# Performance work log

Measured on AMD Instinct MI355X. Metric: run time of the kernel, lower is better.

The kernel has to match this reference:

```python
"""Hybrid diffusion / flow-matching trunk: DEPTH layers run for a context pass and a denoising step.

Each layer (the same weights serve both groups of requests):
  x += 1/2 * gate1 * SwiGLU_1(mod1(RMSNorm(x)))                  (macaron half-step 1)
  u  = mod2(RMSNorm(x)); z = u @ W_in                            (single combined input projection)
  branches on z: differential attention (4 heads), FNet 2-D DFT (4 channel groups),
                 bidirectional chunkwise mLSTM (4 heads)
  each branch -> D_MODEL, merged with per-channel sigmoid gates from u, then W_out
  x += gate2 * merged_out
  x += 1/2 * gate3 * SwiGLU_2(mod3(RMSNorm(x)))                  (macaron half-step 2)
Final RMSNorm. Modulation (shift, scale, gate) x3 = SiLU(cond) @ W_ada + b_ada, cond = c for latent
tokens and the learned vector c_ctx for context tokens.
Context tokens read only context tokens; latent tokens read cached context keys/values (one softmax
over context + latent keys) and seed each mLSTM direction from its cached final context state.

Inputs:
  x_prompt (BATCH, SEQ, D_MODEL)           context tokens of new requests
  x_sample (DEC_BATCH, DEC_SEQ, D_MODEL)   noisy latent tokens (grid rows = DEC_SEQ // GRID_W)
  cache_k  (DEC_BATCH, DEPTH, N_ATTN, PAST_LEN, 2*DH_ATTN)     context keys [k1|k2], no rotary
  cache_v  (DEC_BATCH, DEPTH, N_ATTN, PAST_LEN, 2*DH_ATTN)     context values
  state_C  (DEC_BATCH, DEPTH, 2, N_MLSTM, DH_MLSTM, DH_MLSTM)  final context mLSTM memory (fwd, bwd)
  state_n  (DEC_BATCH, DEPTH, 2, N_MLSTM, DH_MLSTM)            final context normaliser
  state_m  (DEC_BATCH, DEPTH, 2, N_MLSTM)                      final context stabiliser
  c        (DEC_BATCH, D_MODEL)            conditioning vectors of the denoising requests
  c_ctx    (D_MODEL,)                      learned context conditioning vector
  weights stacked with a leading DEPTH axis, plus g_final (D_MODEL,)
Output tuple:
  (y_prompt    (BATCH, SEQ, D_MODEL),
   y_sample    (DEC_BATCH, DEC_SEQ, D_MODEL),
   new_cache_k (BATCH, DEPTH, N_ATTN, SEQ, 2*DH_ATTN),
   new_cache_v (BATCH, DEPTH, N_ATTN, SEQ, 2*DH_ATTN),
   new_state_C (BATCH, DEPTH, 2, N_MLSTM, DH_MLSTM, DH_MLSTM),
   new_state_n (BATCH, DEPTH, 2, N_MLSTM, DH_MLSTM),
   new_state_m (BATCH, DEPTH, 2, N_MLSTM))
"""
import math
import jax
import jax.numpy as jnp
from jax import lax

D_MODEL = 1024
BATCH = 32
SEQ = 256
DEPTH = 2
DEC_BATCH = 4
DEC_SEQ = 1024
PAST_LEN = 256

GRID_W = 64
N_ATTN = 4
DH_ATTN = 64
W_ATTN = N_ATTN * 2 * DH_ATTN
N_FOUR = 4
DG_FOUR = 128
W_FOUR = N_FOUR * DG_FOUR
N_MLSTM = 4
DH_MLSTM = 128
W_MLSTM = N_MLSTM * DH_MLSTM
N_GATE = 4 * N_MLSTM
P_IN = 3 * W_ATTN + W_FOUR + 4 * W_MLSTM + N_GATE
SPLIT_AT = (W_ATTN, 2 * W_ATTN, 3 * W_ATTN, 3 * W_ATTN + W_FOUR,
            3 * W_ATTN + W_FOUR + W_MLSTM, 3 * W_ATTN + W_FOUR + 2 * W_MLSTM,
            3 * W_ATTN + W_FOUR + 3 * W_MLSTM, 3 * W_ATTN + W_FOUR + 4 * W_MLSTM)
N_BRANCH = 3
D_FF = 2816
N_MOD = 9
CHUNK = 64
Q_BLOCK = 128
ROPE_BASE = 10000.0
ROPE_AXIS_PAIRS = DH_ATTN // 4
ATTN_SCALE = DH_ATTN ** -0.5
MLSTM_K_SCALE = DH_MLSTM ** -0.5
EPS = 1e-6


def rms_norm(x, g):
    xf = x.astype(jnp.float32)
    y = xf * lax.rsqrt(jnp.mean(xf * xf, axis=-1, keepdims=True) + EPS)
    return (y * g.astype(jnp.float32)).astype(x.dtype)


def modulate(x, shift, scale):
    return x * (1 + scale[:, None, :]) + shift[:, None, :]


def adaln(cvec, w, b):
    m = jax.nn.silu(cvec) @ w + b
    return jnp.split(m, N_MOD, axis=-1)


def swiglu(u, w_in, w_out):
    a, g = jnp.split(u @ w_in, 2, axis=-1)
    return (jax.nn.silu(a) * g) @ w_out


def grid_rope(n_tok):
    rows = n_tok // GRID_W
    row = jnp.repeat(jnp.arange(rows, dtype=jnp.float32), GRID_W)
    col = (jnp.arange(n_tok) % GRID_W).astype(jnp.float32)
    inv = ROPE_BASE ** (-jnp.arange(ROPE_AXIS_PAIRS, dtype=jnp.float32) / ROPE_AXIS_PAIRS)
    ang = jnp.concatenate([row[:, None] * inv, col[:, None] * inv], axis=-1)
    return jnp.cos(ang), jnp.sin(ang)


def apply_rope(x, cos, sin):
    B, H, T, _ = x.shape
    xm = x.reshape(B, H, T, 2, DH_ATTN)
    c = cos[:, None, :].astype(x.dtype)
    s = sin[:, None, :].astype(x.dtype)
    half = DH_ATTN // 2
    x1, x2 = xm[..., :half], xm[..., half:]
    out = jnp.concatenate([x1 * c - x2 * s, x1 * s + x2 * c], axis=-1)
    return out.reshape(B, H, T, 2 * DH_ATTN)


def diff_lambda(lam_p, lam_init):
    lp = lam_p.astype(jnp.float32)
    return jnp.exp(jnp.sum(lp[0] * lp[1])) - jnp.exp(jnp.sum(lp[2] * lp[3])) + lam_init


def diff_attention(q, k, v, lam, lam_init, g_sub):
    B, H, Tq, _ = q.shape
    nb = Tq // Q_BLOCK
    k1, k2 = k[..., :DH_ATTN], k[..., DH_ATTN:]

    def block(qb):
        s1 = jnp.einsum('bhqd,bhkd->bhqk', qb[..., :DH_ATTN], k1).astype(jnp.float32) * ATTN_SCALE
        s2 = jnp.einsum('bhqd,bhkd->bhqk', qb[..., DH_ATTN:], k2).astype(jnp.float32) * ATTN_SCALE
        p = jax.nn.softmax(s1, axis=-1) - lam * jax.nn.softmax(s2, axis=-1)
        return jnp.einsum('bhqk,bhkd->bhqd', p.astype(v.dtype), v)

    qs = jnp.moveaxis(q.reshape(B, H, nb, Q_BLOCK, 2 * DH_ATTN), 2, 0)
    o = lax.map(block, qs)
    o = jnp.moveaxis(o, 0, 2).reshape(B, H, Tq, 2 * DH_ATTN)
    return rms_norm(o, g_sub) * (1.0 - lam_init)


def fourier_mix(z):
    B, T, _ = z.shape
    zg = z.reshape(B, T, N_FOUR, DG_FOUR).astype(jnp.float32)
    f = jnp.fft.fft2(zg, axes=(1, 3), norm='ortho').real
    return f.reshape(B, T, W_FOUR).astype(z.dtype)


def mlstm_scan(q, k, v, ig, lf, C0, n0, m0):
    B, H, T, D = q.shape
    nc = T // CHUNK

    def chunks(a):
        return jnp.moveaxis(a.reshape((B, H, nc, CHUNK) + a.shape[3:]), 2, 0)

    lower = jnp.tril(jnp.ones((CHUNK, CHUNK), dtype=bool))

    def step(carry, xs):
        C, n, m = carry
        qc, kc, vc, ic, fc = xs
        b = jnp.cumsum(fc, axis=-1)
        logw = jnp.where(lower, b[..., :, None] - b[..., None, :] + ic[..., None, :], -jnp.inf)
        prev = b + m[..., None]
        m_t = jnp.maximum(prev, jnp.max(logw, axis=-1))
        w = jnp.exp(logw - m_t[..., None])
        sp = jnp.exp(prev - m_t)
        s = jnp.einsum('bhtd,bhsd->bhts', qc, kc) * w
        num = sp[..., None] * jnp.einsum('bhvk,bhtk->bhtv', C, qc) + jnp.einsum('bhts,bhsv->bhtv', s, vc)
        den = sp * jnp.einsum('bhk,bhtk->bht', n, qc) + jnp.sum(s, axis=-1)
        h = num / jnp.maximum(jnp.abs(den), jnp.exp(-m_t))[..., None]
        m_new = m_t[..., -1]
        wl = jnp.exp(b[..., -1:] - b + ic - m_new[..., None])
        decay = jnp.exp(b[..., -1] + m - m_new)
        C_new = decay[..., None, None] * C + jnp.einsum('bhs,bhsv,bhsk->bhvk', wl, vc, kc)
        n_new = decay[..., None] * n + jnp.einsum('bhs,bhsk->bhk', wl, kc)
        return (C_new, n_new, m_new), h

    (C1, n1, m1), hs = lax.scan(step, (C0, n0, m0),
                                (chunks(q), chunks(k), chunks(v), chunks(ig), chunks(lf)))
    return jnp.moveaxis(hs, 0, 2).reshape(B, H, T, D), (C1, n1, m1)


def mlstm_bidirectional(q, k, v, ig_f, lf_f, ig_b, lf_b, C0, n0, m0):
    h_f, (Cf, nf, mf) = mlstm_scan(q, k, v, ig_f, lf_f, C0[:, 0], n0[:, 0], m0[:, 0])

    def rev(a):
        return jnp.flip(a, axis=2)

    h_b, (Cb, nb, mb) = mlstm_scan(rev(q), rev(k), rev(v), rev(ig_b), rev(lf_b),
                                   C0[:, 1], n0[:, 1], m0[:, 1])
    return h_f + rev(h_b), (jnp.stack([Cf, Cb], axis=1), jnp.stack([nf, nb], axis=1),
                            jnp.stack([mf, mb], axis=1))


def token_mixer(u, lp, lam_init, ctx):
    B, T, _ = u.shape
    z = u @ lp['w_in']
    za_q, za_k, za_v, zf, zm_q, zm_k, zm_v, zm_o, zg = jnp.split(z, SPLIT_AT, axis=-1)

    def attn_heads(a):
        return a.reshape(B, T, N_ATTN, 2 * DH_ATTN).transpose(0, 2, 1, 3)

    q, k, v = attn_heads(za_q), attn_heads(za_k), attn_heads(za_v)
    if ctx is None:
        q_use, k_use, v_use = q, k, v
    else:
        k_ctx, v_ctx, C0, n0, m0 = ctx
        cos, sin = grid_rope(T)
        q_use = apply_rope(q, cos, sin)
        k_use = jnp.concatenate([k_ctx.astype(k.dtype), apply_rope(k, cos, sin)], axis=2)
        v_use = jnp.concatenate([v_ctx.astype(v.dtype), v], axis=2)
    lam = diff_lambda(lp['attn_lambda'], lam_init)
    a_out = diff_attention(q_use, k_use, v_use, lam, lam_init, lp['g_attn_sub'])
    a_out = a_out.transpose(0, 2, 1, 3).reshape(B, T, W_ATTN)

    f_out = fourier_mix(zf)

    def mlstm_heads(a):
        return a.reshape(B, T, N_MLSTM, DH_MLSTM).transpose(0, 2, 1, 3).astype(jnp.float32)

    mq, mk, mv = mlstm_heads(zm_q), mlstm_heads(zm_k) * MLSTM_K_SCALE, mlstm_heads(zm_v)
    gates = (zg + lp['b_mgate']).astype(jnp.float32).reshape(B, T, 4, N_MLSTM).transpose(2, 0, 3, 1)
    ig_f, lf_f = gates[0], jax.nn.log_sigmoid(gates[1])
    ig_b, lf_b = gates[2], jax.nn.log_sigmoid(gates[3])
    if ctx is None:
        C0 = jnp.zeros((B, 2, N_MLSTM, DH_MLSTM, DH_MLSTM), jnp.float32)
        n0 = jnp.zeros((B, 2, N_MLSTM, DH_MLSTM), jnp.float32)
        m0 = jnp.zeros((B, 2, N_MLSTM), jnp.float32)
    h, (C1, n1, m1) = mlstm_bidirectional(mq, mk, mv, ig_f, lf_f, ig_b, lf_b,
                                          C0.astype(jnp.float32), n0.astype(jnp.float32),
                                          m0.astype(jnp.float32))
    h = rms_norm(h, lp['g_mlstm']).transpose(0, 2, 1, 3).reshape(B, T, W_MLSTM).astype(u.dtype)
    m_out = h * jax.nn.sigmoid(zm_o)

    gb = jax.nn.sigmoid(u @ lp['w_branch_gate']).reshape(B, T, N_BRANCH, D_MODEL)
    merged = (gb[:, :, 0] * (a_out @ lp['w_br_attn'])
              + gb[:, :, 1] * (f_out @ lp['w_br_four'])
              + gb[:, :, 2] * (m_out @ lp['w_br_mlstm']))
    out = merged @ lp['w_out']
    if ctx is None:
        dt = u.dtype
        return out, (k, v, C1.astype(dt), n1.astype(dt), m1.astype(dt))
    return out, None


def trunk_layer(x, mods, lp, lam_init, ctx):
    sh1, sc1, gt1, sh2, sc2, gt2, sh3, sc3, gt3 = mods
    g = lp['g_norm']
    u = modulate(rms_norm(x, g[0]), sh1, sc1)
    x = x + 0.5 * gt1[:, None, :] * swiglu(u, lp['w_ffn1_in'], lp['w_ffn1_out'])
    u = modulate(rms_norm(x, g[1]), sh2, sc2)
    y, ctx_out = token_mixer(u, lp, lam_init, ctx)
    x = x + gt2[:, None, :] * y
    u = modulate(rms_norm(x, g[2]), sh3, sc3)
    x = x + 0.5 * gt3[:, None, :] * swiglu(u, lp['w_ffn2_in'], lp['w_ffn2_out'])
    return x, ctx_out


def setup_inputs(seed: int = 0) -> dict:
    key = jax.random.key(seed)
    ks = jax.random.split(key, 32)
    D = D_MODEL

    def nrm(k, shape, scale):
        return scale * jax.random.normal(k, shape, jnp.float32)

    is_forget = jnp.array([False, True, False, True])
    b_in_gate = nrm(ks[16], (DEPTH, 4, N_MLSTM), 0.1)
    b_fg_gate = 3.0 + 3.0 * jax.random.uniform(ks[17], (DEPTH, 4, N_MLSTM), jnp.float32)
    b_mgate = jnp.where(is_forget[None, :, None], b_fg_gate, b_in_gate).reshape(DEPTH, N_GATE)
    return {
        'x_prompt': nrm(ks[0], (BATCH, SEQ, D), 1.0),
        'x_sample': nrm(ks[1], (DEC_BATCH, DEC_SEQ, D), 1.0),
        'cache_k': nrm(ks[2], (DEC_BATCH, DEPTH, N_ATTN, PAST_LEN, 2 * DH_ATTN), 1.0),
        'cache_v': nrm(ks[3], (DEC_BATCH, DEPTH, N_ATTN, PAST_LEN, 2 * DH_ATTN), 1.0),
        'state_C': nrm(ks[4], (DEC_BATCH, DEPTH, 2, N_MLSTM, DH_MLSTM, DH_MLSTM), 0.3),
        'state_n': nrm(ks[5], (DEC_BATCH, DEPTH, 2, N_MLSTM, DH_MLSTM), 0.3),
        'state_m': nrm(ks[6], (DEC_BATCH, DEPTH, 2, N_MLSTM), 1.0),
        'c': nrm(ks[7], (DEC_BATCH, D), 1.0),
        'c_ctx': nrm(ks[8], (D,), 1.0),
        'w_ada': nrm(ks[9], (DEPTH, D, N_MOD * D), 0.5 * D ** -0.5),
        'b_ada': nrm(ks[10], (DEPTH, N_MOD * D), 0.02),
        'g_norm': 1.0 + nrm(ks[11], (DEPTH, 3, D), 0.02),
        'w_ffn1_in': nrm(ks[12], (DEPTH, D, 2 * D_FF), D ** -0.5),
        'w_ffn1_out': nrm(ks[13], (DEPTH, D_FF, D), D_FF ** -0.5),
        'w_ffn2_in': nrm(ks[14], (DEPTH, D, 2 * D_FF), D ** -0.5),
        'w_ffn2_out': nrm(ks[15], (DEPTH, D_FF, D), D_FF ** -0.5),
        'w_in': nrm(ks[18], (DEPTH, D, P_IN), D ** -0.5),
        'b_mgate': b_mgate,
        'attn_lambda': nrm(ks[19], (DEPTH, 4, DH_ATTN), 0.1),
        'g_attn_sub': 1.0 + nrm(ks[20], (DEPTH, 2 * DH_ATTN), 0.02),
        'g_mlstm': 1.0 + nrm(ks[21], (DEPTH, DH_MLSTM), 0.02),
        'w_branch_gate': nrm(ks[22], (DEPTH, D, N_BRANCH * D), D ** -0.5),
        'w_br_attn': nrm(ks[23], (DEPTH, W_ATTN, D), W_ATTN ** -0.5),
        'w_br_four': nrm(ks[24], (DEPTH, W_FOUR, D), W_FOUR ** -0.5),
        'w_br_mlstm': nrm(ks[25], (DEPTH, W_MLSTM, D), W_MLSTM ** -0.5),
        'w_out': nrm(ks[26], (DEPTH, D, D), D ** -0.5),
        'g_final': 1.0 + nrm(ks[27], (D,), 0.02),
    }


def reference(x_prompt, x_sample, cache_k, cache_v, state_C, state_n, state_m, c, c_ctx,
              w_ada, b_ada, g_norm, w_ffn1_in, w_ffn1_out, w_ffn2_in, w_ffn2_out, w_in, b_mgate,
              attn_lambda, g_attn_sub, g_mlstm, w_branch_gate, w_br_attn, w_br_four, w_br_mlstm,
              w_out, g_final):
    hp = x_prompt
    hs = x_sample
    ks_l, vs_l, Cs_l, ns_l, ms_l = [], [], [], [], []
    for l in range(DEPTH):
        lam_init = 0.8 - 0.6 * math.exp(-0.3 * l)
        lp = {
            'g_norm': g_norm[l], 'w_ffn1_in': w_ffn1_in[l], 'w_ffn1_out': w_ffn1_out[l],
            'w_ffn2_in': w_ffn2_in[l], 'w_ffn2_out': w_ffn2_out[l], 'w_in': w_in[l],
            'b_mgate': b_mgate[l], 'attn_lambda': attn_lambda[l], 'g_attn_sub': g_attn_sub[l],
            'g_mlstm': g_mlstm[l], 'w_branch_gate': w_branch_gate[l], 'w_br_attn': w_br_attn[l],
            'w_br_four': w_br_four[l], 'w_br_mlstm': w_br_mlstm[l], 'w_out': w_out[l],
        }
        mods_ctx = adaln(c_ctx[None, :], w_ada[l], b_ada[l])
        mods_lat = adaln(c, w_ada[l], b_ada[l])
        hp, (k_l, v_l, C_l, n_l, m_l) = trunk_layer(hp, mods_ctx, lp, lam_init, None)
        ctx_l = (cache_k[:, l], cache_v[:, l], state_C[:, l], state_n[:, l], state_m[:, l])
        hs, _ = trunk_layer(hs, mods_lat, lp, lam_init, ctx_l)
        ks_l.append(k_l)
        vs_l.append(v_l)
        Cs_l.append(C_l)
        ns_l.append(n_l)
        ms_l.append(m_l)
    y_prompt = rms_norm(hp, g_final)
    y_sample = rms_norm(hs, g_final)
    new_cache_k = jnp.stack(ks_l, axis=1)
    new_cache_v = jnp.stack(vs_l, axis=1)
    new_state_C = jnp.stack(Cs_l, axis=1)
    new_state_n = jnp.stack(ns_l, axis=1)
    new_state_m = jnp.stack(ms_l, axis=1)
    return (y_prompt, y_sample, new_cache_k, new_cache_v, new_state_C, new_state_n, new_state_m)
```

## Files before the change

kernel.hip:

```cpp
#include <hip/hip_runtime.h>
#include <hip/hip_cooperative_groups.h>
#include <cstdio>
namespace cg = cooperative_groups;

typedef unsigned short u16;
typedef short bf16x8 __attribute__((ext_vector_type(8)));
typedef short bf16x4 __attribute__((ext_vector_type(4)));
typedef float f32x4 __attribute__((ext_vector_type(4)));
#define LAS __attribute__((address_space(3)))

constexpr int D = 1024, NTOK = 12288, NCTX = 8192, DFF = 2816, PIN = 4112, NBIG = 7680, ZLD = 3584, GBLD = 3072;
constexpr int LDS_BYTES = 131072;
#ifndef PROBE
#define PROBE 0
#endif
constexpr float EPS = 1e-6f;
constexpr size_t O_Y = 0, O_CK = 12582912, O_CV = 20971520, O_SC = 29360128, O_SN = 37748736, O_SM = 37814272;

struct Params {
  const float *x_prompt, *x_sample, *cache_k, *cache_v, *state_C, *state_n, *state_m, *c, *c_ctx, *w_ada, *b_ada, *g_norm,
      *w_ffn1_in, *w_ffn1_out, *w_ffn2_in, *w_ffn2_out, *w_in, *b_mgate, *attn_lambda, *g_attn_sub, *g_mlstm, *w_branch_gate,
      *w_br_attn, *w_br_four, *w_br_mlstm, *w_out, *g_final;
  float* out;
  u16 *wt_ffn1_in, *wt_ffn1_out, *wt_ffn2_in, *wt_ffn2_out, *wt_big, *wt_br, *wt_out;
  u16 *u, *zA, *gb, *Yt, *brin, *hdir, *cs1024, *cs256;
  float *mods, *gate, *rope, *lam;
  unsigned* ctr;
};

typedef float f32x2_ __attribute__((ext_vector_type(2)));
typedef __bf16 bf16v2_ __attribute__((ext_vector_type(2)));
__device__ __forceinline__ unsigned cvt_pk_bf16(float lo, float hi) { f32x2_ v = {lo, hi}; bf16v2_ r = __builtin_convertvector(v, bf16v2_); return __builtin_bit_cast(unsigned, r); }
__device__ __forceinline__ u16 f2bf(float f) { return (u16)cvt_pk_bf16(f, 0.f); }
typedef unsigned u32x4 __attribute__((ext_vector_type(4)));
typedef unsigned u32x2 __attribute__((ext_vector_type(2)));
__device__ __forceinline__ float bf2f(u16 h) { return __uint_as_float(((unsigned)h) << 16); }
__device__ __forceinline__ int tid_opaque() { int t = threadIdx.x; asm volatile("" : "+v"(t)); return t; }
__device__ __forceinline__ float sigmoidf_(float x) { return __builtin_amdgcn_rcpf(1.f + __builtin_amdgcn_exp2f(-1.4426950408889634f * x)); }
__device__ __forceinline__ int cond_of(int row) { return row < NCTX ? 0 : 1 + ((row - NCTX) >> 10); }
__device__ __forceinline__ float lam_init_of(int l) { return l == 0 ? 0.2f : (0.8f - 0.6f * 0.74081822068f); }


#define XB_TMO      128
#define XB_XCNT(j)  (256  + 64 * (j))
#define XB_XSUB(j)  (1280 + 64 * (j))
#define XB_XGEN(j)  (2304 + 64 * (j))
#define XB_TOP      3328
#define XB_TOPGEN   3392
#define XCD_BAR_WORDS 3456
#define XB_CTR      3520
#define BAR_TOTAL_WORDS 3584
#define XB_SPIN_CAP (1u << 18)
__device__ __forceinline__ unsigned xb_ld(unsigned* p)              { return __hip_atomic_load(p, __ATOMIC_RELAXED, __HIP_MEMORY_SCOPE_AGENT); }
__device__ __forceinline__ unsigned xb_add(unsigned* p, unsigned v) { return __hip_atomic_fetch_add(p, v, __ATOMIC_RELAXED, __HIP_MEMORY_SCOPE_AGENT); }
__device__ __forceinline__ unsigned xb_xcc_id() { return (unsigned)__builtin_amdgcn_s_getreg((3 << 11) | 20) & 0xFu; }
#define XB_SPIN(cond, bar) do { unsigned _sp = 0; while (cond) { __builtin_amdgcn_s_sleep(1); \
    if ((++_sp & 255u) == 0u) { if (xb_ld(&(bar)[XB_TMO])) break; if (_sp > XB_SPIN_CAP) { atomicAdd(&(bar)[XB_TMO], 1u); break; } } } } while (0)
struct XcdBarrier { unsigned* bar; unsigned x; volatile LAS unsigned* st; };
__device__ __forceinline__ XcdBarrier xcd_barrier_post(unsigned* bar, volatile LAS unsigned* st) {
  XcdBarrier b; b.bar = bar; b.x = xb_xcc_id(); b.st = st;
  if (threadIdx.x == 0) (void)xb_add(&bar[XB_XCNT(b.x)], 1u);
  return b;
}
__device__ __forceinline__ void xcd_barrier_complete(unsigned* bar, unsigned x, unsigned& nloc, unsigned& nx) {
  const unsigned G = gridDim.x * gridDim.y * gridDim.z;
  unsigned sum, cnt, mine, sp = 0u;
  for (;;) {
    sum = 0u; cnt = 0u; mine = 0u;
#pragma unroll
    for (unsigned j = 0; j < 16; ++j) { const unsigned c = xb_ld(&bar[XB_XCNT(j)]); sum += c; cnt += (c > 0u) ? 1u : 0u; mine = (j == x) ? c : mine; }
    if (sum == G) break;
    __builtin_amdgcn_s_sleep(1);
    if ((++sp & 255u) == 0u) { if (xb_ld(&bar[XB_TMO])) break; if (sp > XB_SPIN_CAP) { atomicAdd(&bar[XB_TMO], 1u); break; } }
  }
  nloc = mine > 0u ? mine : 1u; nx = cnt > 0u ? cnt : 1u;
}
__device__ __forceinline__ void xcd_barrier(const XcdBarrier& b) {
  asm volatile("s_waitcnt vmcnt(0)" ::: "memory");
  __syncthreads();
  if (threadIdx.x == 0) {
    unsigned* bar = b.bar;
    __builtin_amdgcn_s_waitcnt(0);
    unsigned nloc = b.st[0], nx = b.st[1];
    if (nloc == 0u) { xcd_barrier_complete(bar, b.x, nloc, nx); b.st[0] = nloc; b.st[1] = nx; }
    const unsigned old = xb_add(&bar[XB_XSUB(b.x)], 1u);
    const unsigned gen = old / nloc;
    if (old + 1u == (gen + 1u) * nloc) {
      __builtin_amdgcn_fence(__ATOMIC_RELEASE, "agent");
      asm volatile("s_waitcnt vmcnt(0)" ::: "memory");
      const unsigned og = xb_add(&bar[XB_TOP], 1u);
      const unsigned tg = og / nx;
      if (og + 1u == (tg + 1u) * nx) xb_add(&bar[XB_TOPGEN], 1u);
      else XB_SPIN(xb_ld(&bar[XB_TOPGEN]) == tg, bar);
      __builtin_amdgcn_fence(__ATOMIC_ACQUIRE, "agent");
      xb_add(&bar[XB_XGEN(b.x)], 1u);
      asm volatile("s_waitcnt vmcnt(0)" ::: "memory");
    } else {
      XB_SPIN(xb_ld(&bar[XB_XGEN(b.x)]) == gen, bar);
      __builtin_amdgcn_fence(__ATOMIC_ACQUIRE, "agent");
      asm volatile("s_waitcnt vmcnt(0)" ::: "memory");
    }
  }
  __syncthreads();
}

constexpr int BM = 256, BK = 64, HALF = 128, HTB = HALF * BK * 2;
__device__ __forceinline__ int lds_byte(int r, int c) { const int st = (r >> 4) * 2 + (c >> 5), rr = r & 15, cc = c & 31, ob = rr * 64 + cc * 2; return st * 1024 + (ob ^ (((ob >> 9) & 1) << 5)); }
__device__ __forceinline__ void stage_rc(int b, int& R, int& C) { const int st = b / 1024, sb = b % 1024, swz = sb ^ (((sb >> 9) & 1) << 5); R = (st >> 1) * 16 + swz / 64; C = (st & 1) * 32 + (swz % 64) / 2; }
__device__ __forceinline__ int perm32(int rho) { const int n = rho >> 4, i = rho & 15; return 8 * (i >> 2) + 4 * n + (i & 3); }

struct GUnit { const char* A; const char* B; int pm, pn, aux; };

__device__ __forceinline__ bool tile_order(int L, int nM, int nN, int& pm, int& pn) {
  const int nwg = nM * nN; if (L >= nwg) return false;
  int wgid = L; { const int q = nwg / 8, r = nwg % 8, xcd = wgid % 8, off = wgid / 8; wgid = (xcd < r ? xcd * (q + 1) : r * (q + 1) + (xcd - r) * q) + off; }
  const int nig = 8 * nN, gid = wgid / nig, fm = gid * 8, gsz = (nM - fm) < 8 ? (nM - fm) : 8;
  pm = fm + ((wgid % nig) % gsz); pn = (wgid % nig) / gsz; return true;
}

template <class Sched, class Epi>
__device__ __forceinline__ void gemm_phase(LAS unsigned char* lds, const int lda, const int ldb, const int K, const Sched& S, const Epi& E) {
  const int tid = tid_opaque(), wid = __builtin_amdgcn_readfirstlane(tid >> 6), lane = tid & 63, wr = wid >> 2, wc = wid & 3, fr = lane & 15, fq = lane >> 4;
  const int nt = K / BK;
  unsigned voffA[2], voffB[2];
#pragma unroll
  for (int i = 0; i < 2; ++i) { int R, C; stage_rc(tid * 16 + i * 8192, R, C); const int Rb = (R & ~31) + perm32(R & 31);
    voffA[i] = (unsigned)(R * lda + C) * 2u; voffB[i] = (unsigned)(Rb * ldb + C) * 2u; }
  const size_t kstep = (size_t)(BK * 2);
  const size_t hstepA = (size_t)HALF * lda * 2, hstepB = (size_t)HALF * ldb * 2;
  const unsigned ldsw = (unsigned)wid * 1024u;
  const int aoff = lds_byte(wr * 64 + fr, fq * 8), boff = lds_byte(wc * 32 + fr, fq * 8);
#define PG8_SA(b, h) (((b) * 2 + (h)) * HTB)
#define PG8_SB(b, h) ((4 + (b) * 2 + (h)) * HTB)
#define PG8_STAGE(bufoff, gbase, voff) do { _Pragma("unroll") for (int _i = 0; _i < 2; ++_i) \
    __builtin_amdgcn_global_load_lds((const unsigned*)((const char*)(gbase) + (voff)[_i]), (LAS unsigned*)(lds + (bufoff) + ldsw + _i * 8192), 16, 0, 0); } while (0)
#define PG8_LDA(dst, b, h) do { _Pragma("unroll") for (int m = 0; m < 4; ++m) _Pragma("unroll") for (int k = 0; k < 2; ++k) dst[m][k] = *(const LAS bf16x8*)(lds + PG8_SA(b, h) + aoff + m * 2048 + k * 1024); } while (0)
#define PG8_LDB(dst, b, h) do { _Pragma("unroll") for (int n = 0; n < 2; ++n) _Pragma("unroll") for (int k = 0; k < 2; ++k) dst[n][k] = *(const LAS bf16x8*)(lds + PG8_SB(b, h) + boff + n * 2048 + k * 1024); } while (0)
#define PG8_MMA(ai, bj, At, Bt) do { __builtin_amdgcn_s_setprio(1); _Pragma("unroll") for (int m = 0; m < 4; ++m) _Pragma("unroll") for (int n = 0; n < 2; ++n) _Pragma("unroll") for (int k = 0; k < 2; ++k) \
    acc[ai][bj][m][n] = __builtin_amdgcn_mfma_f32_16x16x32_bf16(Bt[n][k], At[m][k], acc[ai][bj][m][n], 0, 0, 0); __builtin_amdgcn_s_setprio(0); } while (0)
#define PG8_WAIT_V(n) asm volatile("s_waitcnt vmcnt(" #n ")" ::: "memory")
#define PG8_WAIT_L(n) asm volatile("s_waitcnt lgkmcnt(" #n ")" ::: "memory")
#define PG8_BAR __builtin_amdgcn_s_barrier()
#define PG8_SCHED __builtin_amdgcn_sched_barrier(0)
  GUnit cur, nxt; int ui = 0;
  if (!S.next(0, cur)) return;
  f32x4 acc[2][2][4][2];
#pragma unroll
  for (int a = 0; a < 2; ++a)
#pragma unroll
    for (int b = 0; b < 2; ++b)
#pragma unroll
      for (int m = 0; m < 4; ++m)
#pragma unroll
        for (int n = 0; n < 2; ++n) acc[a][b][m][n] = (f32x4){0.f, 0.f, 0.f, 0.f};
  bf16x8 At[4][2], B0[2][2], B1[2][2];
  const char* cA = cur.A; const char* cB = cur.B;
  PG8_STAGE(PG8_SB(0, 0), cB, voffB); PG8_STAGE(PG8_SA(0, 0), cA, voffA); PG8_STAGE(PG8_SB(0, 1), cB + hstepB, voffB); PG8_STAGE(PG8_SA(0, 1), cA + hstepA, voffA);
  if (wr == 1) PG8_BAR;
  PG8_WAIT_V(4); PG8_BAR;
  PG8_STAGE(PG8_SB(1, 0), cB + kstep, voffB); PG8_STAGE(PG8_SA(1, 0), cA + kstep, voffA); PG8_STAGE(PG8_SB(1, 1), cB + hstepB + kstep, voffB);
  PG8_WAIT_V(6); PG8_BAR;
  for (;;) {
    const bool has_next = S.next(ui + 1, nxt);
    const char* nA = has_next ? nxt.A : cA; const char* nB = has_next ? nxt.B : cB;
    for (int t = 0; t < nt; t += 2) {
      const bool last = (t == nt - 2);
      const char* a1 = cA + (size_t)(t + 1) * kstep;
      const char* a2 = last ? nA : cA + (size_t)(t + 2) * kstep; const char* b2 = last ? nB : cB + (size_t)(t + 2) * kstep;
      const char* a3 = a2 + kstep; const char* b3 = b2 + kstep;
      PG8_LDB(B0, 0, 0); PG8_SCHED; PG8_LDA(At, 0, 0); PG8_STAGE(PG8_SA(1, 1), a1 + hstepA, voffA);
      PG8_WAIT_L(8); PG8_BAR; PG8_WAIT_L(0); PG8_MMA(0, 0, At, B0); PG8_BAR; PG8_SCHED;
      PG8_LDB(B1, 0, 1); PG8_STAGE(PG8_SB(0, 0), b2, voffB);
      PG8_BAR; PG8_WAIT_L(0); PG8_MMA(0, 1, At, B1); PG8_BAR;
      PG8_LDA(At, 0, 1); PG8_STAGE(PG8_SA(0, 0), a2, voffA);
      PG8_BAR; PG8_WAIT_L(0); PG8_MMA(1, 0, At, B0); PG8_BAR; PG8_SCHED;
      PG8_STAGE(PG8_SB(0, 1), b2 + hstepB, voffB);
      PG8_WAIT_V(6); PG8_BAR; PG8_MMA(1, 1, At, B1); PG8_BAR;
      PG8_LDB(B0, 1, 0); PG8_SCHED; PG8_LDA(At, 1, 0); PG8_STAGE(PG8_SA(0, 1), a2 + hstepA, voffA);
      PG8_WAIT_L(8); PG8_BAR; PG8_WAIT_L(0); PG8_MMA(0, 0, At, B0); PG8_BAR; PG8_SCHED;
      PG8_LDB(B1, 1, 1); PG8_STAGE(PG8_SB(1, 0), b3, voffB);
      PG8_BAR; PG8_WAIT_L(0); PG8_MMA(0, 1, At, B1); PG8_BAR;
      PG8_LDA(At, 1, 1); PG8_STAGE(PG8_SA(1, 0), a3, voffA);
      PG8_BAR; PG8_WAIT_L(0); PG8_MMA(1, 0, At, B0); PG8_BAR; PG8_SCHED;
      PG8_STAGE(PG8_SB(1, 1), b3 + hstepB, voffB);
      PG8_WAIT_V(6); PG8_BAR; PG8_MMA(1, 1, At, B1); PG8_BAR;
    }
    E(acc, cur, wr, wc, fr, fq);
    if (!has_next) break;
#pragma unroll
    for (int a = 0; a < 2; ++a)
#pragma unroll
      for (int b = 0; b < 2; ++b)
#pragma unroll
        for (int m = 0; m < 4; ++m)
#pragma unroll
          for (int n = 0; n < 2; ++n) acc[a][b][m][n] = (f32x4){0.f, 0.f, 0.f, 0.f};
    cur = nxt; cA = nA; cB = nB; ++ui;
  }
  PG8_WAIT_V(0);
  if (wr == 0) PG8_BAR;
  PG8_BAR;
#undef PG8_SA
#undef PG8_SB
#undef PG8_STAGE
#undef PG8_LDA
#undef PG8_LDB
#undef PG8_MMA
#undef PG8_WAIT_V
#undef PG8_WAIT_L
#undef PG8_BAR
#undef PG8_SCHED
}

struct TileSched {
  const u16* A; const u16* B; int lda, ldb, nM, nN, G, c;
  __device__ __forceinline__ bool next(int i, GUnit& u) const {
    int pm, pn; if (!tile_order(i * G + c, nM, nN, pm, pn)) return false;
    u.pm = pm; u.pn = pn; u.aux = 0; u.A = (const char*)(A + (size_t)pm * BM * lda); u.B = (const char*)(B + (size_t)pn * BM * ldb); return true;
  }
};
struct BranchSched {
  const u16* brin; const u16* wbr; int G, c;
  __device__ __forceinline__ bool next(int i, GUnit& u) const {
    int pm, pn; const int ti = i / 3, br = i - ti * 3; if (!tile_order(ti * G + c, 48, 4, pm, pn)) return false;
    u.pm = pm; u.pn = pn; u.aux = br; u.A = (const char*)(brin + (size_t)br * NTOK * 512 + (size_t)pm * BM * 512); u.B = (const char*)(wbr + (size_t)br * D * 512 + (size_t)pn * BM * 512); return true;
  }
};
struct OneSched { GUnit u; __device__ __forceinline__ bool next(int i, GUnit& o) const { if (i != 0) return false; o = u; return true; } };

__device__ __forceinline__ bf16x8 pack8(const f32x4& a, const f32x4& b) {
  u32x4 o; o[0] = cvt_pk_bf16(a[0], a[1]); o[1] = cvt_pk_bf16(a[2], a[3]); o[2] = cvt_pk_bf16(b[0], b[1]); o[3] = cvt_pk_bf16(b[2], b[3]); return __builtin_bit_cast(bf16x8, o);
}
__device__ __forceinline__ bf16x4 pack4(float a, float b, float c, float d) { u32x2 o; o[0] = cvt_pk_bf16(a, b); o[1] = cvt_pk_bf16(c, d); return __builtin_bit_cast(bf16x4, o); }

struct EpiSwiglu {
  u16* h;
  __device__ __forceinline__ void operator()(const f32x4 (&acc)[2][2][4][2], const GUnit& u, int wr, int wc, int fr, int fq) const {
    const int row0 = u.pm * BM + wr * 64 + fr, col0 = u.pn * 128 + wc * 32 + fq * 8;
#pragma unroll
    for (int ai = 0; ai < 2; ++ai)
#pragma unroll
      for (int m = 0; m < 4; ++m) {
        f32x4 r[2];
#pragma unroll
        for (int n = 0; n < 2; ++n)
#pragma unroll
          for (int j = 0; j < 4; ++j) { const float a = acc[ai][0][m][n][j], g = acc[ai][1][m][n][j]; r[n][j] = a * sigmoidf_(a) * g; }
        *(bf16x8*)(h + (size_t)(row0 + ai * HALF + m * 16) * DFF + col0) = pack8(r[0], r[1]);
      }
  }
};
struct EpiResid {
  float* x; const float* gatev; float coef;
  __device__ __forceinline__ void operator()(const f32x4 (&acc)[2][2][4][2], const GUnit& u, int wr, int wc, int fr, int fq) const {
    const int row0 = u.pm * BM + wr * 64 + fr, col0 = u.pn * BM + wc * 32 + fq * 8;
    const float* gp = gatev + cond_of(u.pm * BM) * 9216 + col0;
    f32x4 g[2][2];
#pragma unroll
    for (int bj = 0; bj < 2; ++bj)
#pragma unroll
      for (int n = 0; n < 2; ++n) g[bj][n] = coef * *(const f32x4*)(gp + bj * HALF + n * 4);
#pragma unroll
    for (int ai = 0; ai < 2; ++ai)
#pragma unroll
      for (int mp = 0; mp < 2; ++mp) {
        f32x4 xv[2][2][2];
#pragma unroll
        for (int mm = 0; mm < 2; ++mm)
#pragma unroll
          for (int bj = 0; bj < 2; ++bj)
#pragma unroll
            for (int n = 0; n < 2; ++n) xv[mm][bj][n] = *(const f32x4*)(x + (size_t)(row0 + ai * HALF + (mp * 2 + mm) * 16) * D + col0 + bj * HALF + n * 4);
#pragma unroll
        for (int mm = 0; mm < 2; ++mm)
#pragma unroll
          for (int bj = 0; bj < 2; ++bj)
#pragma unroll
            for (int n = 0; n < 2; ++n) *(f32x4*)(x + (size_t)(row0 + ai * HALF + (mp * 2 + mm) * 16) * D + col0 + bj * HALF + n * 4) = xv[mm][bj][n] + g[bj][n] * acc[ai][bj][mp * 2 + mm][n];
      }
  }
};
struct EpiBig {
  u16 *zA, *gb, *Yt; float* out; int l;
  __device__ __forceinline__ void operator()(const f32x4 (&acc)[2][2][4][2], const GUnit& u, int wr, int wc, int fr, int fq) const {
    const int row0 = u.pm * BM + wr * 64 + fr; const int pn = u.pn; const int colw = wc * 32 + fq * 8;
#pragma unroll
    for (int ai = 0; ai < 2; ++ai)
#pragma unroll
      for (int m = 0; m < 4; ++m) {
        const int row = row0 + ai * HALF + m * 16;
#pragma unroll
        for (int bj = 0; bj < 2; ++bj) {
          const int c = pn * BM + bj * HALF + colw;
          f32x4 v0 = acc[ai][bj][m][0], v1 = acc[ai][bj][m][1];
          if (pn < 6) {
            *(bf16x8*)(zA + (size_t)row * ZLD + c) = pack8(v0, v1);
            if (pn >= 2 && row < NCTX) {
              const int cc = (c - 512) & 511, hh = cc >> 7, d = cc & 127, b = row >> 8, t = row & 255;
              float* o = out + (pn < 4 ? O_CK : O_CV) + ((((size_t)(b * 2 + l) * 4 + hh) * 256 + t) * 128 + d);
              *(f32x4*)o = v0; *(f32x4*)(o + 4) = v1;
            }
          } else if (pn < 10) {
            const int cp = c - 1536, g = cp >> 8, j = cp & 255, cs = j >> 7, np = j & 127;
            u16* base;
            if (row < NCTX) { const int b = row >> 8, t = row & 255; base = Yt + (size_t)b * 512 * 512 + (size_t)(g * 128 + np) * 512 + cs * 256 + t;
#pragma unroll
              for (int q = 0; q < 4; ++q) { base[(size_t)q * 512] = f2bf(v0[q]); base[(size_t)(q + 4) * 512] = f2bf(v1[q]); }
            } else { const int rr = row - NCTX, b = rr >> 10, t = rr & 1023; base = Yt + (size_t)32 * 512 * 512 + (size_t)b * 512 * 2048 + (size_t)(g * 128 + np) * 2048 + cs * 1024 + t;
#pragma unroll
              for (int q = 0; q < 4; ++q) { base[(size_t)q * 2048] = f2bf(v0[q]); base[(size_t)(q + 4) * 2048] = f2bf(v1[q]); }
            }
          } else if (pn < 18) {
            if (pn == 12 || pn == 13) { v0 *= 0.08838834764831845f; v1 *= 0.08838834764831845f; }
            if (pn >= 16) {
#pragma unroll
              for (int q = 0; q < 4; ++q) { v0[q] = sigmoidf_(v0[q]); v1[q] = sigmoidf_(v1[q]); }
            }
            *(bf16x8*)(zA + (size_t)row * ZLD + (c - 1024)) = pack8(v0, v1);
          } else {
#pragma unroll
            for (int q = 0; q < 4; ++q) { v0[q] = sigmoidf_(v0[q]); v1[q] = sigmoidf_(v1[q]); }
            *(bf16x8*)(gb + (size_t)row * GBLD + (c - 4608)) = pack8(v0, v1);
          }
        }
      }
  }
};
struct EpiBranch {
  float* tmp; const u16* gb; u16* merged;
  __device__ __forceinline__ void operator()(const f32x4 (&acc)[2][2][4][2], const GUnit& u, int wr, int wc, int fr, int fq) const {
    const int row0 = u.pm * BM + wr * 64 + fr, col0 = u.pn * BM + wc * 32 + fq * 8; const int br = u.aux;
#pragma unroll
    for (int ai = 0; ai < 2; ++ai)
#pragma unroll
      for (int m = 0; m < 4; ++m) {
        const int row = row0 + ai * HALF + m * 16;
        bf16x8 g8[2]; f32x4 tv[2][2];
#pragma unroll
        for (int bj = 0; bj < 2; ++bj) { const int c = col0 + bj * HALF;
          g8[bj] = *(const bf16x8*)(gb + (size_t)row * GBLD + br * D + c);
          if (br > 0) { const float* tp = tmp + (size_t)row * D + c; tv[bj][0] = *(const f32x4*)tp; tv[bj][1] = *(const f32x4*)(tp + 4); } }
#pragma unroll
        for (int bj = 0; bj < 2; ++bj) { const int c = col0 + bj * HALF;
          f32x4 r0, r1;
#pragma unroll
          for (int q = 0; q < 4; ++q) { r0[q] = bf2f((u16)g8[bj][q]) * acc[ai][bj][m][0][q]; r1[q] = bf2f((u16)g8[bj][q + 4]) * acc[ai][bj][m][1][q]; }
          if (br > 0) { r0 += tv[bj][0]; r1 += tv[bj][1]; }
          float* tp = tmp + (size_t)row * D + c;
          if (br < 2) { *(f32x4*)tp = r0; *(f32x4*)(tp + 4) = r1; }
          else *(bf16x8*)(merged + (size_t)row * D + c) = pack8(r0, r1); }
      }
  }
};
struct EpiFour {
  u16* fo; float scale;
  __device__ __forceinline__ void operator()(const f32x4 (&acc)[2][2][4][2], const GUnit& u, int wr, int wc, int fr, int fq) const {
    const int row0 = u.pm + wr * 64 + fr, col0 = u.pn * BM + wc * 32 + fq * 8;
#pragma unroll
    for (int ai = 0; ai < 2; ++ai)
#pragma unroll
      for (int m = 0; m < 4; ++m)
#pragma unroll
        for (int bj = 0; bj < 2; ++bj)
          *(bf16x8*)(fo + (size_t)(row0 + ai * HALF + m * 16) * 512 + col0 + bj * HALF) = pack8(acc[ai][bj][m][0] * scale, acc[ai][bj][m][1] * scale);
  }
};

struct TrJob { const float* src; u16* dst; int lds_, ldd, k0, ns0, nd0, mode; };
__device__ __forceinline__ void tr_decode(const Params& p, int l, int j, TrJob& t) {
  t.mode = 0;
  if (j < 352 || (j >= 528 && j < 880)) { const bool second = j >= 528; const int q = second ? j - 528 : j; const int kt = q / 22, nb = q % 22;
    t.src = (second ? p.w_ffn2_in : p.w_ffn1_in) + (size_t)l * D * 2 * DFF; t.dst = second ? p.wt_ffn2_in : p.wt_ffn1_in; t.lds_ = 2 * DFF; t.ldd = D; t.k0 = kt * 64; t.ns0 = nb * 256; t.nd0 = 0; t.mode = 1; }
  else if (j < 528 || (j >= 880 && j < 1056)) { const bool second = j >= 880; const int q = second ? j - 880 : j - 352; const int kt = q >> 2, nb = q & 3;
    t.src = (second ? p.w_ffn2_out : p.w_ffn1_out) + (size_t)l * DFF * D; t.dst = second ? p.wt_ffn2_out : p.wt_ffn1_out; t.lds_ = D; t.ldd = DFF; t.k0 = kt * 64; t.ns0 = nb * 256; t.nd0 = t.ns0; }
  else if (j < 1280) { const int q = j - 1056, kt = q / 14, nb = q % 14; t.src = p.w_in + (size_t)l * D * PIN; t.dst = p.wt_big; t.lds_ = PIN; t.ldd = D; t.k0 = kt * 64;
    if (nb < 6) { t.ns0 = nb * 256; t.nd0 = t.ns0; } else { t.ns0 = 2048 + (nb - 6) * 256; t.nd0 = t.ns0 + 512; } }
  else if (j < 1472) { const int q = j - 1280, kt = q / 12, nb = q % 12; t.src = p.w_branch_gate + (size_t)l * D * 3 * D; t.dst = p.wt_big; t.lds_ = 3 * D; t.ldd = D; t.k0 = kt * 64; t.ns0 = nb * 256; t.nd0 = 4608 + t.ns0; }
  else if (j < 1568) { const int q = j - 1472, br = q >> 5, jj = q & 31, kt = jj >> 2, nb = jj & 3;
    t.src = (br == 0 ? p.w_br_attn : br == 1 ? p.w_br_four : p.w_br_mlstm) + (size_t)l * 512 * D; t.dst = p.wt_br + (size_t)br * D * 512; t.lds_ = D; t.ldd = 512; t.k0 = kt * 64; t.ns0 = nb * 256; t.nd0 = t.ns0; }
  else { const int q = j - 1568, kt = q >> 2, nb = q & 3; t.src = p.w_out + (size_t)l * D * D; t.dst = p.wt_out; t.lds_ = D; t.ldd = D; t.k0 = kt * 64; t.ns0 = nb * 256; t.nd0 = t.ns0; }
}
__device__ __forceinline__ void tr_load(const TrJob& t, int tid, f32x4 (&r)[8]) {
#pragma unroll
  for (int i = 0; i < 8; ++i) { const int idx = tid + i * 512, kk = idx >> 6, c4 = idx & 63; r[i] = *(const f32x4*)(t.src + (size_t)(t.k0 + kk) * t.lds_ + t.ns0 + c4 * 4); }
}

__device__ void wf_job(const Params& p, int l, int job, LAS float* sm) {
  const int tid = tid_opaque();
  const int g = job >> 5, kb = (job >> 1) & 15, jh = job & 1; LAS float* W = sm; LAS float* ct = sm + 64 * 129;
  __syncthreads();
  for (int i = tid; i < 64 * 32; i += 512) { const int kk = i >> 5, c4 = i & 31;
    const float4 v = *(const float4*)(p.w_in + ((size_t)l * D + kb * 64 + kk) * PIN + 1536 + g * 128 + c4 * 4);
    LAS float* s = W + kk * 129 + c4 * 4; s[0] = v.x; s[1] = v.y; s[2] = v.z; s[3] = v.w; }
  if (tid < 128) ct[tid] = cospif((float)tid / 64.f);
  __syncthreads();
  const int kk = tid & 63, jg = tid >> 6; float a[16];
#pragma unroll
  for (int q = 0; q < 16; ++q) a[q] = 0.f;
  const int jbase = jh * 128 + jg * 16;
  for (int c = 0; c < 128; ++c) { const float w = W[kk * 129 + c];
#pragma unroll
    for (int q = 0; q < 16; ++q) { const int j = jbase + q; const int idx = jh ? ((c * (j - 128) - 32) & 127) : ((c * j) & 127); a[q] += w * ct[idx]; } }
#pragma unroll
  for (int q = 0; q < 16; ++q) p.wt_big[(size_t)(1536 + g * 256 + jbase + q) * D + kb * 64 + kk] = f2bf(a[q]);
}

__device__ void mods_job(const Params& p, int job, LAS float* sm) {
  const int tid = tid_opaque();
  const int l = job / 72, cb = job % 72; LAS float* sc = sm; LAS float* part = sm + 5 * 1024;
  __syncthreads();
  for (int i = tid; i < 5 * 1024; i += 512) { const int ci = i >> 10, k = i & 1023; const float v = ci == 0 ? p.c_ctx[k] : p.c[(ci - 1) * D + k]; sc[i] = v * sigmoidf_(v); }
  __syncthreads();
  const int cg4 = tid & 31, kp = tid >> 5; f32x4 a[5];
#pragma unroll
  for (int ci = 0; ci < 5; ++ci) a[ci] = (f32x4){0.f, 0.f, 0.f, 0.f};
  const float* wp = p.w_ada + ((size_t)l * D + kp * 64) * 9216 + cb * 128 + cg4 * 4;
#pragma unroll 8
  for (int k = 0; k < 64; ++k) { const f32x4 w = *(const f32x4*)(wp + (size_t)k * 9216);
#pragma unroll
    for (int ci = 0; ci < 5; ++ci) a[ci] += sc[ci * 1024 + kp * 64 + k] * w; }
#pragma unroll
  for (int ci = 0; ci < 5; ++ci)
#pragma unroll
    for (int q = 0; q < 4; ++q) part[(kp * 5 + ci) * 128 + cg4 * 4 + q] = a[ci][q];
  __syncthreads();
  for (int o = tid; o < 640; o += 512) { const int ci = o >> 7, cc = o & 127; float s = p.b_ada[(size_t)l * 9216 + cb * 128 + cc];
    for (int q = 0; q < 16; ++q) s += part[(q * 5 + ci) * 128 + cc];
    p.mods[((size_t)l * 5 + ci) * 9216 + cb * 128 + cc] = s; }
}

__device__ void prep_seg(const Params& p, int l, int seg, LAS unsigned char* lds) {
  const int tid = tid_opaque(); LAS float* sm = (LAS float*)lds; LAS int* s_job = (LAS int*)(lds + 131072 - 16);
  const int qi = 8 + l * 2 + seg;
  const int npre = seg ? 128 : (l == 0 ? 144 : 0), trofs = seg ? 528 : 0, ntr = seg ? 1104 : 528;
  const int trbase = npre, njobs = npre + ntr;
  int job;
  for (;;) {
    __syncthreads();
    if (tid == 0) *s_job = (int)atomicAdd(p.ctr + XB_CTR + qi, 1u);
    __syncthreads();
    job = *s_job;
    if (job >= trbase) break;
    if (seg) wf_job(p, l, job, sm); else mods_job(p, job, sm);
  }
  if (job >= njobs) return;
  f32x4 r[8]; TrJob t;
  tr_decode(p, l, job - trbase + trofs, t); tr_load(t, tid, r);
  for (;;) {
    __syncthreads();
#pragma unroll
    for (int i = 0; i < 8; ++i) { const int idx = tid + i * 512, kk = idx >> 6, c4 = idx & 63; LAS float* s = sm + kk * 257 + c4 * 4; s[0] = r[i][0]; s[1] = r[i][1]; s[2] = r[i][2]; s[3] = r[i][3]; }
    if (tid == 0) *s_job = (int)atomicAdd(p.ctr + XB_CTR + qi, 1u);
    __syncthreads();
    const int nextjob = *s_job; const TrJob cur = t;
    if (nextjob < njobs) { tr_decode(p, l, nextjob - trbase + trofs, t); tr_load(t, tid, r); }
#pragma unroll
    for (int i = 0; i < 4; ++i) { const int unit = tid + i * 512, nn = unit >> 3, ch = unit & 7; bf16x8 o;
#pragma unroll
      for (int q = 0; q < 8; ++q) o[q] = (short)f2bf(sm[(ch * 8 + q) * 257 + nn]);
      int drow;
      if (cur.mode == 1) { const int col = cur.ns0 + nn, isg = col >= DFF, hid = col - isg * DFF; drow = (hid >> 7) * 256 + isg * 128 + (hid & 127); } else drow = cur.nd0 + nn;
      *(bf16x8*)(cur.dst + (size_t)drow * cur.ldd + cur.k0 + ch * 8) = o; }
    if (nextjob >= njobs) break;
  }
}

__device__ void phase0(const Params& p, LAS unsigned char* lds) {
  const int tid = tid_opaque(); const int G = gridDim.x;
  if (blockIdx.x == 0 && tid >= 64 && tid < 66) { const int l = tid - 64; const float* lp = p.attn_lambda + l * 256; float s1 = 0.f, s2 = 0.f;
    for (int i = 0; i < 64; ++i) { s1 += lp[i] * lp[64 + i]; s2 += lp[128 + i] * lp[192 + i]; }
    p.lam[l] = expf(s1) - expf(s2) + lam_init_of(l); }
  const int gtid = blockIdx.x * 512 + tid, gn = G * 512;
  for (int i = gtid; i < 1024 * 2048; i += gn) { const int tp = i >> 11, col = i & 2047, t = col & 1023, s = col >> 10; const int r = (t * tp) & 1023; const float x = (float)r / 512.f;
    p.cs1024[i] = f2bf(s ? -sinpif(x) : cospif(x)); }
  for (int i = gtid; i < 256 * 512; i += gn) { const int tp = i >> 9, col = i & 511, t = col & 255, s = col >> 8; const int r = (t * tp) & 255; const float x = (float)r / 128.f;
    p.cs256[i] = f2bf(s ? -sinpif(x) : cospif(x)); }
  for (int i = gtid; i < 1024 * 32; i += gn) { const int t = i >> 5, pp = i & 31; const float pos = pp < 16 ? (float)(t >> 6) : (float)(t & 63);
    const float inv = powf(10000.f, -(float)(pp & 15) / 16.f); float s, c; sincosf(pos * inv, &s, &c); p.rope[2 * i] = c; p.rope[2 * i + 1] = s; }
  for (int i = gtid; i < NTOK * D / 4; i += gn) { const float4 v = (i < NCTX * D / 4) ? ((const float4*)p.x_prompt)[i] : ((const float4*)p.x_sample)[i - NCTX * D / 4]; ((float4*)p.out)[i] = v; }
}

__device__ __forceinline__ float wave_sum(float v) {
#pragma unroll
  for (int o = 32; o >= 1; o >>= 1) v += __shfl_xor(v, o);
  return v;
}
__device__ void norm_phase(const Params& p, int l, int which, LAS unsigned char* lds) {
  const int tid = tid_opaque(), wid = tid >> 6, lane = tid & 63; const bool gates = which == 1;
  LAS float* Wg = (LAS float*)lds; LAS float* ur = Wg + 16384 + wid * 1024;
  if (gates) { __syncthreads();
    for (int i = tid; i < 4096; i += 512) { const int k = i >> 2, q = i & 3; const float4 v = *(const float4*)(p.w_in + ((size_t)l * D + k) * PIN + 4096 + q * 4);
      LAS float* s = Wg + k * 16 + q * 4; s[0] = v.x; s[1] = v.y; s[2] = v.z; s[3] = v.w; }
    __syncthreads(); }
  float* X = p.out;
  f32x4 v[4], vn[4];
  { const int rg0 = blockIdx.x; if (rg0 < NTOK / 8) { const float* xr = X + (size_t)(rg0 * 8 + wid) * D;
#pragma unroll
      for (int i = 0; i < 4; ++i) v[i] = *(const f32x4*)(xr + i * 256 + lane * 4); } }
  for (int rg = blockIdx.x; rg < NTOK / 8; rg += gridDim.x) {
    const int row = rg * 8 + wid; float* xr = X + (size_t)row * D;
    const int rgn = rg + gridDim.x;
    if (rgn < NTOK / 8) { const float* xn = X + (size_t)(rgn * 8 + wid) * D;
#pragma unroll
      for (int i = 0; i < 4; ++i) vn[i] = *(const f32x4*)(xn + i * 256 + lane * 4); }
    float ss = 0.f;
#pragma unroll
    for (int i = 0; i < 4; ++i) ss += v[i][0] * v[i][0] + v[i][1] * v[i][1] + v[i][2] * v[i][2] + v[i][3] * v[i][3];
    ss = wave_sum(ss); const float rstd = rsqrtf(ss * (1.f / 1024.f) + EPS);
    if (which == 3) {
#pragma unroll
      for (int i = 0; i < 4; ++i) { const f32x4 g = *(const f32x4*)(p.g_final + i * 256 + lane * 4); *(f32x4*)(xr + i * 256 + lane * 4) = v[i] * rstd * g; }
    } else {
      const float* md = p.mods + ((size_t)l * 5 + cond_of(row)) * 9216 + which * 3 * 1024; const float* gn = p.g_norm + ((size_t)l * 3 + which) * D;
#pragma unroll
      for (int i = 0; i < 4; ++i) { const int c = i * 256 + lane * 4; const f32x4 g = *(const f32x4*)(gn + c), sh = *(const f32x4*)(md + c), sc = *(const f32x4*)(md + 1024 + c);
        v[i] = v[i] * rstd * g * (1.f + sc) + sh;
        *(bf16x4*)(p.u + (size_t)row * D + c) = pack4(v[i][0], v[i][1], v[i][2], v[i][3]); }
      if (gates) {
        __syncthreads();
#pragma unroll
        for (int i = 0; i < 4; ++i) { LAS float* s = ur + i * 256 + lane * 4; s[0] = v[i][0]; s[1] = v[i][1]; s[2] = v[i][2]; s[3] = v[i][3]; }
        __syncthreads();
        const int j = lane & 15, kp = lane >> 4; float a = 0.f;
#pragma unroll 8
        for (int kk = 0; kk < 256; ++kk) a += ur[kk * 4 + kp] * Wg[(kk * 4 + kp) * 16 + j];
        a += __shfl_xor(a, 16); a += __shfl_xor(a, 32);
        if (lane < 16) { a += p.b_mgate[l * 16 + j]; if ((j >> 2) & 1) a = fminf(a, 0.f) - log1pf(__expf(-fabsf(a))); p.gate[(size_t)row * 16 + j] = a; }
      }
    }
#pragma unroll
    for (int i = 0; i < 4; ++i) v[i] = vn[i];
  }
}

__device__ void attn_item(const Params& p, int l, int item, LAS unsigned char* lds) {
  const int tid = tid_opaque(), wid = tid >> 6, lane = tid & 63, fr = lane & 15, fq = lane >> 4;
  const bool lat = item < 128; int b, h, qb, seqbase, nkt;
  if (lat) { b = item >> 5; h = (item >> 3) & 3; qb = item & 7; seqbase = NCTX + b * 1024; nkt = 20; }
  else { const int i2 = item - 128; b = i2 >> 3; h = (i2 >> 1) & 3; qb = i2 & 1; seqbase = b * 256; nkt = 4; }
  LAS unsigned char* Ks = lds; LAS unsigned char* VT = lds + 64 * 272;
  const float2* rope = (const float2*)p.rope;
  const int qtok = qb * 128 + wid * 16 + fr;
  bf16x8 Qf[2][2];
  { const u16* qp = p.zA + (size_t)(seqbase + qtok) * ZLD + h * 128;
#pragma unroll
    for (int i = 0; i < 2; ++i)
#pragma unroll
      for (int kk = 0; kk < 2; ++kk) Qf[i][kk] = *(const bf16x8*)(qp + i * 64 + kk * 32 + fq * 8);
    if (lat) {
#pragma unroll
      for (int j = 0; j < 8; ++j) { const float2 cs = rope[qtok * 32 + fq * 8 + j];
#pragma unroll
        for (int i = 0; i < 2; ++i) { const float x1 = bf2f((u16)Qf[i][0][j]), x2 = bf2f((u16)Qf[i][1][j]);
          Qf[i][0][j] = (short)f2bf(x1 * cs.x - x2 * cs.y); Qf[i][1][j] = (short)f2bf(x1 * cs.y + x2 * cs.x); } }
    }
  }
  f32x4 O[2][8];
#pragma unroll
  for (int i = 0; i < 2; ++i)
#pragma unroll
    for (int d = 0; d < 8; ++d) O[i][d] = (f32x4){0.f, 0.f, 0.f, 0.f};
  float mrun[2] = {-1e30f, -1e30f}, lrun[2] = {0.f, 0.f};
  const float sc = 0.125f * 1.4426950408889634f;
  const int skey = tid >> 3, ssub = tid & 7, smap = ssub >> 2, spg = ssub & 3, sd1 = smap * 64 + spg * 8;
  f32x4 kraw[4], vraw[4]; float2 rcs[8];
#define ATT_ISSUE(kt_) do { const int kt__ = (kt_); const int gk = kt__ * 64 + skey, gkv = kt__ * 64 + lane; \
    if (lat && kt__ < 4) { const float* kp = p.cache_k + ((((size_t)(b * 2 + l) * 4 + h) * 256 + gk) * 128) + sd1; \
      kraw[0] = *(const f32x4*)kp; kraw[1] = *(const f32x4*)(kp + 4); kraw[2] = *(const f32x4*)(kp + 32); kraw[3] = *(const f32x4*)(kp + 36); \
      const float* vp = p.cache_v + ((((size_t)(b * 2 + l) * 4 + h) * 256 + gkv) * 128) + wid * 16; \
      vraw[0] = *(const f32x4*)vp; vraw[1] = *(const f32x4*)(vp + 4); vraw[2] = *(const f32x4*)(vp + 8); vraw[3] = *(const f32x4*)(vp + 12); \
    } else { const int tok = lat ? gk - 256 : gk, tokv = lat ? gkv - 256 : gkv; const u16* kp = p.zA + (size_t)(seqbase + tok) * ZLD + 512 + h * 128 + sd1; \
      kraw[0] = *(const f32x4*)kp; kraw[1] = *(const f32x4*)(kp + 32); \
      const u16* vp = p.zA + (size_t)(seqbase + tokv) * ZLD + 1024 + h * 128 + wid * 16; vraw[0] = *(const f32x4*)vp; vraw[1] = *(const f32x4*)(vp + 8); \
      if (lat) { _Pragma("unroll") for (int j = 0; j < 8; ++j) rcs[j] = rope[tok * 32 + spg * 8 + j]; } } } while (0)
  ATT_ISSUE(0);
  for (int kt = 0; kt < nkt; ++kt) {
    __syncthreads();
    { float x1[8], x2[8];
      if (lat && kt < 4) {
#pragma unroll
        for (int j = 0; j < 4; ++j) { x1[j] = kraw[0][j]; x1[j + 4] = kraw[1][j]; x2[j] = kraw[2][j]; x2[j + 4] = kraw[3][j]; }
      } else { const bf16x8 a = __builtin_bit_cast(bf16x8, kraw[0]), bb = __builtin_bit_cast(bf16x8, kraw[1]);
#pragma unroll
        for (int j = 0; j < 8; ++j) { x1[j] = bf2f((u16)a[j]); x2[j] = bf2f((u16)bb[j]); }
        if (lat) {
#pragma unroll
          for (int j = 0; j < 8; ++j) { const float2 cs = rcs[j]; const float o1 = x1[j] * cs.x - x2[j] * cs.y, o2 = x1[j] * cs.y + x2[j] * cs.x; x1[j] = o1; x2[j] = o2; }
        }
      }
      bf16x8 o1, o2;
      { u32x4 t1, t2;
#pragma unroll
        for (int j = 0; j < 4; ++j) { t1[j] = cvt_pk_bf16(x1[2 * j], x1[2 * j + 1]); t2[j] = cvt_pk_bf16(x2[2 * j], x2[2 * j + 1]); }
        o1 = __builtin_bit_cast(bf16x8, t1); o2 = __builtin_bit_cast(bf16x8, t2); }
      *(LAS bf16x8*)(Ks + skey * 272 + sd1 * 2) = o1; *(LAS bf16x8*)(Ks + skey * 272 + (sd1 + 32) * 2) = o2;
    }
    { const int key = lane, d0 = wid * 16; u16 xv[16];
      if (lat && kt < 4) {
#pragma unroll
        for (int q = 0; q < 4; ++q)
#pragma unroll
          for (int j = 0; j < 4; ++j) xv[q * 4 + j] = f2bf(vraw[q][j]);
      } else { const bf16x8 a = __builtin_bit_cast(bf16x8, vraw[0]), bb = __builtin_bit_cast(bf16x8, vraw[1]);
#pragma unroll
        for (int j = 0; j < 8; ++j) { xv[j] = (u16)a[j]; xv[j + 8] = (u16)bb[j]; } }
      const int pos = (key & 32) | (((key >> 2) & 3) << 3) | (((key >> 4) & 1) << 2) | (key & 3);
#pragma unroll
      for (int i = 0; i < 16; ++i) *(LAS u16*)(VT + (d0 + i) * 144 + pos * 2) = xv[i];
    }
    if (kt + 1 < nkt) ATT_ISSUE(kt + 1);
    __syncthreads();
    bf16x8 Pf[2][2];
#pragma unroll
    for (int i = 0; i < 2; ++i) {
      f32x4 S[4];
#pragma unroll
      for (int st = 0; st < 4; ++st) { S[st] = (f32x4){0.f, 0.f, 0.f, 0.f};
#pragma unroll
        for (int kk = 0; kk < 2; ++kk) { const bf16x8 Kf = *(const LAS bf16x8*)(Ks + (st * 16 + fr) * 272 + (i * 64 + kk * 32 + fq * 8) * 2);
          S[st] = __builtin_amdgcn_mfma_f32_16x16x32_bf16(Kf, Qf[i][kk], S[st], 0, 0, 0); } }
      float mx = -1e30f;
#pragma unroll
      for (int st = 0; st < 4; ++st)
#pragma unroll
        for (int j = 0; j < 4; ++j) mx = fmaxf(mx, S[st][j]);
      mx = fmaxf(mx, __shfl_xor(mx, 16)); mx = fmaxf(mx, __shfl_xor(mx, 32));
      const float mnew = fmaxf(mrun[i], mx), alpha = __builtin_amdgcn_exp2f((mrun[i] - mnew) * sc); mrun[i] = mnew;
      float ls = 0.f;
#pragma unroll
      for (int st = 0; st < 4; ++st)
#pragma unroll
        for (int j = 0; j < 4; ++j) { const float pv = __builtin_amdgcn_exp2f((S[st][j] - mnew) * sc); ls += pv; S[st][j] = pv; }
      lrun[i] = lrun[i] * alpha + ls;
#pragma unroll
      for (int d = 0; d < 8; ++d) O[i][d] *= alpha;
#pragma unroll
      for (int ks = 0; ks < 2; ++ks)
#pragma unroll
        for (int j = 0; j < 1; ++j) Pf[i][ks] = pack8(S[2 * ks], S[2 * ks + 1]);
    }
#pragma unroll
    for (int d = 0; d < 8; ++d)
#pragma unroll
      for (int ks = 0; ks < 2; ++ks) { const bf16x8 Vf = *(const LAS bf16x8*)(VT + (d * 16 + fr) * 144 + (ks * 32 + fq * 8) * 2);
        O[0][d] = __builtin_amdgcn_mfma_f32_16x16x32_bf16(Vf, Pf[0][ks], O[0][d], 0, 0, 0);
        O[1][d] = __builtin_amdgcn_mfma_f32_16x16x32_bf16(Vf, Pf[1][ks], O[1][d], 0, 0, 0); }
  }
#undef ATT_ISSUE
  float inv[2];
#pragma unroll
  for (int i = 0; i < 2; ++i) { float lt = lrun[i]; lt += __shfl_xor(lt, 16); lt += __shfl_xor(lt, 32); inv[i] = 1.f / lt; }
  const float lam = p.lam[l], li = lam_init_of(l); const float i0 = inv[0], i1 = inv[1] * lam;
  float ss = 0.f;
#pragma unroll
  for (int d = 0; d < 8; ++d)
#pragma unroll
    for (int j = 0; j < 4; ++j) { const float o = O[0][d][j] * i0 - O[1][d][j] * i1; O[0][d][j] = o; ss += o * o; }
  ss += __shfl_xor(ss, 16); ss += __shfl_xor(ss, 32);
  const float rstd = rsqrtf(ss * (1.f / 128.f) + EPS) * (1.f - li);
  u16* op = p.brin + (size_t)(seqbase + qtok) * 512 + h * 128 + fq * 4; const float* gs = p.g_attn_sub + l * 128 + fq * 4;
#pragma unroll
  for (int d = 0; d < 8; ++d) { const f32x4 g = *(const f32x4*)(gs + d * 16);
    *(bf16x4*)(op + d * 16) = pack4(O[0][d][0] * rstd * g[0], O[0][d][1] * rstd * g[1], O[0][d][2] * rstd * g[2], O[0][d][3] * rstd * g[3]); }
}

__device__ void mlstm_item(const Params& p, int l, int item, LAS unsigned char* lds) {
  const int tid = tid_opaque(), wid = tid >> 6, lane = tid & 63, fr = lane & 15, fq = lane >> 4;
  const bool lat = item < 32; int b, h, dir, seqbase, T;
  if (lat) { b = item >> 3; h = (item >> 1) & 3; dir = item & 1; seqbase = NCTX + b * 1024; T = 1024; }
  else { const int i2 = item - 32; b = i2 >> 3; h = (i2 >> 1) & 3; dir = i2 & 1; seqbase = b * 256; T = 256; }
  const int nch = T >> 6;
  LAS unsigned char* Qs = lds; LAS unsigned char* Ks = lds + 17408; LAS unsigned char* KTs = lds + 34816; LAS unsigned char* VTs = lds + 53248;
  LAS unsigned char* Cs = lds + 71680; LAS unsigned char* Ss = lds + 106496; LAS float* fl = (LAS float*)(lds + 115712);
  LAS float* a_s = fl; LAS float* g_s = fl + 64; LAS float* sp_s = fl + 128; LAS float* wl_s = fl + 192; LAS float* em_s = fl + 256; LAS float* nq_s = fl + 320;
  LAS float* denp = fl + 384; LAS float* nvec = fl + 512; LAS float* scal = fl + 640;
  const size_t sidx = ((size_t)(b * 2 + l) * 2 + dir) * 4 + h;
  f32x4 accC[8];
  __syncthreads();
  if (lat) { const float* cp = p.state_C + sidx * 16384 + (size_t)(wid * 16 + fr) * 128 + fq * 4;
#pragma unroll
    for (int kt = 0; kt < 8; ++kt) accC[kt] = *(const f32x4*)(cp + kt * 16);
    if (tid < 128) nvec[tid] = p.state_n[sidx * 128 + tid];
  } else {
#pragma unroll
    for (int kt = 0; kt < 8; ++kt) accC[kt] = (f32x4){0.f, 0.f, 0.f, 0.f};
    if (tid < 128) nvec[tid] = 0.f;
  }
#pragma unroll
  for (int kt = 0; kt < 8; ++kt) *(LAS bf16x4*)(Cs + (wid * 16 + fr) * 272 + (kt * 16 + fq * 4) * 2) = pack4(accC[kt][0], accC[kt][1], accC[kt][2], accC[kt][3]);
  float mst = lat ? p.state_m[sidx] : 0.f;
  f32x4 qraw[2], kraw[2], vraw[2]; float igr = 0.f, lfr = 0.f;
#define ML_ISSUE(ch_) do { const int ch__ = (ch_); { const int pos = tid >> 3, c16 = (tid & 7) * 16; const int gp_ = ch__ * 64 + pos, tok = dir ? T - 1 - gp_ : gp_; \
      const u16* zp = p.zA + (size_t)(seqbase + tok) * ZLD + h * 128 + c16; \
      qraw[0] = *(const f32x4*)(zp + 1536); qraw[1] = *(const f32x4*)(zp + 1536 + 8); kraw[0] = *(const f32x4*)(zp + 2048); kraw[1] = *(const f32x4*)(zp + 2048 + 8); } \
    { const int gp_ = ch__ * 64 + lane, tok = dir ? T - 1 - gp_ : gp_; const u16* vp = p.zA + (size_t)(seqbase + tok) * ZLD + 2560 + h * 128 + wid * 16; \
      vraw[0] = *(const f32x4*)vp; vraw[1] = *(const f32x4*)(vp + 8); \
      if (wid == 0) { const float* gp = p.gate + (size_t)(seqbase + tok) * 16 + dir * 8 + h; igr = gp[0]; lfr = gp[4]; } } } while (0)
  ML_ISSUE(0);
  for (int ch = 0; ch < nch; ++ch) {
    if (wid == 0) {
      const float ig = igr, lf = lfr; float bs = lf;
#pragma unroll
      for (int o = 1; o < 64; o <<= 1) { const float t = __shfl_up(bs, o); if (lane >= o) bs += t; }
      const float a = ig - bs; float gm = a;
#pragma unroll
      for (int o = 1; o < 64; o <<= 1) { const float t = __shfl_up(gm, o); if (lane >= o) gm = fmaxf(gm, t); }
      gm = fmaxf(gm, mst);
      const float g63 = __shfl(gm, 63), b63 = __shfl(bs, 63);
      a_s[lane] = a; g_s[lane] = gm; sp_s[lane] = __expf(mst - gm); wl_s[lane] = __expf(a - g63); em_s[lane] = __expf(-(bs + gm));
      if (lane == 0) { scal[0] = __expf(mst - g63); scal[1] = b63 + g63; } }
    { const int pos = tid >> 3, c16 = (tid & 7) * 16;
      *(LAS f32x4*)(Qs + pos * 272 + c16 * 2) = qraw[0]; *(LAS f32x4*)(Qs + pos * 272 + c16 * 2 + 16) = qraw[1];
      *(LAS f32x4*)(Ks + pos * 272 + c16 * 2) = kraw[0]; *(LAS f32x4*)(Ks + pos * 272 + c16 * 2 + 16) = kraw[1]; }
    { const bf16x8 v0 = __builtin_bit_cast(bf16x8, vraw[0]), v1 = __builtin_bit_cast(bf16x8, vraw[1]);
#pragma unroll
      for (int i = 0; i < 8; ++i) { *(LAS u16*)(VTs + (wid * 16 + i) * 144 + lane * 2) = (u16)v0[i]; *(LAS u16*)(VTs + (wid * 16 + 8 + i) * 144 + lane * 2) = (u16)v1[i]; } }
    if (ch + 1 < nch) ML_ISSUE(ch + 1);
    __syncthreads();
    { const float wl = wl_s[lane]; const bf16x8 k0 = *(const LAS bf16x8*)(Ks + lane * 272 + wid * 32), k1 = *(const LAS bf16x8*)(Ks + lane * 272 + wid * 32 + 16);
#pragma unroll
      for (int i = 0; i < 8; ++i) { *(LAS u16*)(KTs + (wid * 16 + i) * 144 + lane * 2) = f2bf(bf2f((u16)k0[i]) * wl); *(LAS u16*)(KTs + (wid * 16 + 8 + i) * 144 + lane * 2) = f2bf(bf2f((u16)k1[i]) * wl); } }
    { const int tt = wid & 3, spq = wid >> 2; const int t = tt * 16 + fr; const float gt = g_s[t]; float dsum = 0.f;
      bf16x8 Qf[4];
#pragma unroll
      for (int kk = 0; kk < 4; ++kk) Qf[kk] = *(const LAS bf16x8*)(Qs + t * 272 + (kk * 32 + fq * 8) * 2);
#pragma unroll
      for (int s2 = 0; s2 < 2; ++s2) { const int st = spq * 2 + s2; f32x4 acc = (f32x4){0.f, 0.f, 0.f, 0.f};
        if (st <= tt) {
#pragma unroll
          for (int kk = 0; kk < 4; ++kk) { const bf16x8 Kf = *(const LAS bf16x8*)(Ks + (st * 16 + fr) * 272 + (kk * 32 + fq * 8) * 2); acc = __builtin_amdgcn_mfma_f32_16x16x32_bf16(Kf, Qf[kk], acc, 0, 0, 0); }
        }
        float vv[4];
#pragma unroll
        for (int j = 0; j < 4; ++j) { const int s = st * 16 + fq * 4 + j; const float w = (s <= t) ? __expf(a_s[s] - gt) : 0.f; vv[j] = acc[j] * w; dsum += vv[j]; }
        *(LAS bf16x4*)(Ss + t * 144 + (st * 16 + fq * 4) * 2) = pack4(vv[0], vv[1], vv[2], vv[3]); }
      dsum += __shfl_xor(dsum, 16); dsum += __shfl_xor(dsum, 32);
      if (fq == 0) denp[spq * 64 + t] = dsum; }
    { const int t = tid >> 3, part = tid & 7; const bf16x8 q0 = *(const LAS bf16x8*)(Qs + t * 272 + part * 32), q1 = *(const LAS bf16x8*)(Qs + t * 272 + part * 32 + 16); float s = 0.f;
#pragma unroll
      for (int i = 0; i < 8; ++i) s += nvec[part * 16 + i] * bf2f((u16)q0[i]) + nvec[part * 16 + 8 + i] * bf2f((u16)q1[i]);
      s += __shfl_xor(s, 1); s += __shfl_xor(s, 2); s += __shfl_xor(s, 4);
      if (part == 0) nq_s[t] = s; }
    __syncthreads();
    const float decay = scal[0];
    { const int tt = wid & 3, vh = wid >> 2; const int t = tt * 16 + fr; const float spt = sp_s[t]; const float den = spt * nq_s[t] + denp[t] + denp[64 + t];
      const float rdn = 1.f / fmaxf(fabsf(den), em_s[t]);
      bf16x8 Qf[4], Sf[2];
#pragma unroll
      for (int kk = 0; kk < 4; ++kk) Qf[kk] = *(const LAS bf16x8*)(Qs + t * 272 + (kk * 32 + fq * 8) * 2);
#pragma unroll
      for (int ks = 0; ks < 2; ++ks) Sf[ks] = *(const LAS bf16x8*)(Ss + t * 144 + (ks * 32 + fq * 8) * 2);
      const int gp_ = ch * 64 + t, tok = dir ? T - 1 - gp_ : gp_; u16* hp = p.hdir + ((size_t)dir * NTOK + seqbase + tok) * 512 + h * 128 + fq * 4;
#pragma unroll
      for (int v4 = 0; v4 < 4; ++v4) { const int vt = vh * 4 + v4; f32x4 aS = (f32x4){0.f, 0.f, 0.f, 0.f}, aI = (f32x4){0.f, 0.f, 0.f, 0.f};
#pragma unroll
        for (int kk = 0; kk < 4; ++kk) { const bf16x8 Cf = *(const LAS bf16x8*)(Cs + (vt * 16 + fr) * 272 + (kk * 32 + fq * 8) * 2); aS = __builtin_amdgcn_mfma_f32_16x16x32_bf16(Cf, Qf[kk], aS, 0, 0, 0); }
#pragma unroll
        for (int ks = 0; ks < 2; ++ks) { const bf16x8 Vf = *(const LAS bf16x8*)(VTs + (vt * 16 + fr) * 144 + (ks * 32 + fq * 8) * 2); aI = __builtin_amdgcn_mfma_f32_16x16x32_bf16(Vf, Sf[ks], aI, 0, 0, 0); }
        *(bf16x4*)(hp + vt * 16) = pack4((spt * aS[0] + aI[0]) * rdn, (spt * aS[1] + aI[1]) * rdn, (spt * aS[2] + aI[2]) * rdn, (spt * aS[3] + aI[3]) * rdn); } }
    float nsum = 0.f;
    { bf16x8 Vf[2];
#pragma unroll
      for (int ks = 0; ks < 2; ++ks) Vf[ks] = *(const LAS bf16x8*)(VTs + (wid * 16 + fr) * 144 + (ks * 32 + fq * 8) * 2);
#pragma unroll
      for (int kt = 0; kt < 8; ++kt) { accC[kt] *= decay;
#pragma unroll
        for (int ks = 0; ks < 2; ++ks) { const bf16x8 Kf = *(const LAS bf16x8*)(KTs + (kt * 16 + fr) * 144 + (ks * 32 + fq * 8) * 2); accC[kt] = __builtin_amdgcn_mfma_f32_16x16x32_bf16(Kf, Vf[ks], accC[kt], 0, 0, 0); } }
      if (tid < 128) {
#pragma unroll
        for (int q = 0; q < 8; ++q) { const bf16x8 kv = *(const LAS bf16x8*)(KTs + tid * 144 + q * 16);
#pragma unroll
          for (int i = 0; i < 8; ++i) nsum += bf2f((u16)kv[i]); } } }
    mst = scal[1];
    __syncthreads();
#pragma unroll
    for (int kt = 0; kt < 8; ++kt) *(LAS bf16x4*)(Cs + (wid * 16 + fr) * 272 + (kt * 16 + fq * 4) * 2) = pack4(accC[kt][0], accC[kt][1], accC[kt][2], accC[kt][3]);
    if (tid < 128) nvec[tid] = decay * nvec[tid] + nsum;
  }
#undef ML_ISSUE
  if (!lat) {
    float* cpb = p.out + O_SC + sidx * 16384; const unsigned coff = (unsigned)((wid * 16 + fr) * 128 + fq * 4);
#pragma unroll
    for (int kt = 0; kt < 8; ++kt) *(f32x4*)(cpb + (coff + kt * 16)) = accC[kt];
    __syncthreads();
    if (tid < 128) p.out[O_SN + sidx * 128 + tid] = nvec[tid];
    if (tid == 0) p.out[O_SM + sidx] = mst;
  }
}

__device__ void mixers_phase(const Params& p, int ci, int l, LAS unsigned char* lds, int mask = 7) {
  __shared__ int s_item;
  const int tid = tid_opaque();
  for (;;) {
    __syncthreads();
    if (tid == 0) s_item = (int)atomicAdd(p.ctr + XB_CTR + ci, 1u);
    __syncthreads();
    const int item = s_item;
    if (item >= 768) break;
    const int ty = (item < 32 || (item >= 192 && item < 256)) ? 4 : ((item < 64 || (item >= 256 && item < 512)) ? 1 : 2);
    if (!(mask & ty)) continue;
    if (ty == 4) {
      OneSched S; int ld; float scale;
      if (item < 32) { const int b = item >> 3, mt = (item >> 1) & 3, nt = item & 1; ld = 2048; scale = 1.f / sqrtf(1024.f * 128.f);
        S.u.A = (const char*)(p.cs1024 + (size_t)mt * 256 * 2048); S.u.B = (const char*)(p.Yt + (size_t)32 * 512 * 512 + (size_t)b * 512 * 2048 + (size_t)nt * 256 * 2048);
        S.u.pm = NCTX + b * 1024 + mt * 256; S.u.pn = nt; S.u.aux = 0; }
      else { const int i2 = item - 192, b = i2 >> 1, nt = i2 & 1; ld = 512; scale = 1.f / sqrtf(256.f * 128.f);
        S.u.A = (const char*)p.cs256; S.u.B = (const char*)(p.Yt + (size_t)b * 512 * 512 + (size_t)nt * 256 * 512);
        S.u.pm = b * 256; S.u.pn = nt; S.u.aux = 0; }
      EpiFour E{p.brin + (size_t)NTOK * 512, scale};
      gemm_phase(lds, ld, ld, ld, S, E);
    } else if (ty == 1) mlstm_item(p, l, item < 64 ? item - 32 : 32 + (item - 256), lds);
    else attn_item(p, l, item < 192 ? item - 64 : 128 + (item - 512), lds);
  }
}

__device__ void mpost_phase(const Params& p, int l) {
  const int tid = tid_opaque(), wid = tid >> 6, lane = tid & 63;
  for (int row = blockIdx.x * 8 + wid; row < NTOK; row += gridDim.x * 8) {
    const bf16x8 hf = *(const bf16x8*)(p.hdir + (size_t)row * 512 + lane * 8), hb = *(const bf16x8*)(p.hdir + ((size_t)NTOK + row) * 512 + lane * 8);
    const bf16x8 mo = *(const bf16x8*)(p.zA + (size_t)row * ZLD + 3072 + lane * 8);
    float s[8], ss = 0.f;
#pragma unroll
    for (int i = 0; i < 8; ++i) { s[i] = bf2f((u16)hf[i]) + bf2f((u16)hb[i]); ss += s[i] * s[i]; }
    ss += __shfl_xor(ss, 1); ss += __shfl_xor(ss, 2); ss += __shfl_xor(ss, 4); ss += __shfl_xor(ss, 8);
    const float rstd = rsqrtf(ss * (1.f / 128.f) + EPS); const float* g = p.g_mlstm + l * 128 + (lane & 15) * 8; bf16x8 o;
#pragma unroll
    for (int i = 0; i < 8; ++i) o[i] = (short)f2bf(s[i] * rstd * g[i] * bf2f((u16)mo[i]));
    *(bf16x8*)(p.brin + ((size_t)2 * NTOK + row) * 512 + lane * 8) = o;
  }
}

__global__ void __launch_bounds__(512) fwd_megakernel(Params p_) {
  const Params& p = *(const Params*)(const __attribute__((address_space(4))) void*)__builtin_amdgcn_kernarg_segment_ptr();
  extern __shared__ __attribute__((aligned(16))) unsigned char shm_[];
  LAS unsigned char* lds = (LAS unsigned char*)shm_;
  cg::grid_group grid = cg::this_grid();
  const int G = gridDim.x, c = blockIdx.x;
  __shared__ uint4 xb_words;
  if (threadIdx.x == 0) xb_words = make_uint4(0u, 0u, 0u, 0u);
  __syncthreads();
  const XcdBarrier xb = xcd_barrier_post(p.ctr, (volatile LAS unsigned*)&xb_words);
#define GSYNC() xcd_barrier(xb)
  if (p.out == nullptr) grid.sync();
  for (int ph = 0; ph < 25; ++ph) {
    const int l = ph == 0 ? 0 : (ph - 1) / 12, kind = ph == 0 ? -1 : (ph - 1) - l * 12;
    const float* md = p.mods + (size_t)l * 5 * 9216;
    int hl = -1, hs = 0;
    if (kind == -1) { phase0(p, lds); hl = 0; hs = 0; }
    else if (kind == 0 || kind == 3 || kind == 9) {
      const int k = kind == 0 ? 0 : (kind == 3 ? 1 : 2);
      norm_phase(p, l, k, lds);
      if (kind == 0 && l == 1) { hl = 1; hs = 0; }
      if (kind == 3) { hl = l; hs = 1; }
    } else if (kind == 1 || kind == 10) {
      TileSched S{p.u, kind == 1 ? p.wt_ffn1_in : p.wt_ffn2_in, D, D, 48, 22, G, c}; EpiSwiglu E{p.zA}; gemm_phase(lds, D, D, D, S, E);
      if (kind == 1) { hl = l; hs = 1; } else if (l == 0) { hl = 1; hs = 0; }
    } else if (kind == 2 || kind == 11 || kind == 8) {
      const bool isout = kind == 8; const int Kd = isout ? D : DFF;
      TileSched S{isout ? p.u : p.zA, isout ? p.wt_out : (kind == 2 ? p.wt_ffn1_out : p.wt_ffn2_out), Kd, Kd, 48, 4, G, c};
      EpiResid E{p.out, md + (isout ? 5 : (kind == 2 ? 2 : 8)) * 1024, isout ? 1.0f : 0.5f}; gemm_phase(lds, Kd, Kd, Kd, S, E);
      if (kind == 2) { hl = l; hs = 1; } else if (l == 0) { hl = 1; hs = 0; }
    } else if (kind == 4) { TileSched S{p.u, p.wt_big, D, D, 48, 30, G, c}; EpiBig E{p.zA, p.gb, p.Yt, p.out, l}; gemm_phase(lds, D, D, D, S, E); }
    else if (kind == 5) mixers_phase(p, l, l, lds);
    else if (kind == 6) mpost_phase(p, l);
    else { BranchSched S{p.brin, p.wt_br, G, c}; EpiBranch E{(float*)p.zA, p.gb, p.u}; gemm_phase(lds, 512, 512, 512, S, E); if (l == 0) { hl = 1; hs = 0; } }
    if (hl >= 0) prep_seg(p, hl, hs, lds);
    GSYNC();
  }
  norm_phase(p, 0, 3, lds);
}

extern "C" void kernel_launch(void* const* d_in, const int* in_sizes, int n_in, void* d_out, int out_size, void* d_ws, size_t ws_size, hipStream_t stream) {
  static int grid_blocks = 0;
  if (!grid_blocks) {
    int dev = 0, cus = 0, per_cu = 0;
    hipGetDevice(&dev);
    hipDeviceGetAttribute(&cus, hipDeviceAttributeMultiprocessorCount, dev);
    hipFuncSetAttribute((const void*)fwd_megakernel, hipFuncAttributeMaxDynamicSharedMemorySize, LDS_BYTES);
    hipOccupancyMaxActiveBlocksPerMultiprocessor(&per_cu, (const void*)fwd_megakernel, 512, LDS_BYTES);
    if (per_cu < 1) per_cu = 1;
    grid_blocks = cus * 1;
    (void)hipGetLastError();
  }
  Params p{};
  const float** ip = (const float**)&p;
  for (int i = 0; i < 27; ++i) ip[i] = (const float*)d_in[i];
  p.out = (float*)d_out;
  char* w = (char*)d_ws; size_t off = 0;
  auto take = [&](size_t bytes) { char* r = w + off; off += (bytes + 255) & ~(size_t)255; return r; };
  p.wt_ffn1_in = (u16*)take((size_t)2 * DFF * D * 2); p.wt_ffn1_out = (u16*)take((size_t)D * DFF * 2);
  p.wt_ffn2_in = (u16*)take((size_t)2 * DFF * D * 2); p.wt_ffn2_out = (u16*)take((size_t)D * DFF * 2);
  p.wt_big = (u16*)take((size_t)NBIG * D * 2); p.wt_br = (u16*)take((size_t)3 * D * 512 * 2); p.wt_out = (u16*)take((size_t)D * D * 2);
  p.u = (u16*)take((size_t)NTOK * D * 2);
  p.zA = (u16*)take((size_t)NTOK * ZLD * 2); p.gb = (u16*)take((size_t)NTOK * GBLD * 2);
  p.Yt = (u16*)take((size_t)NTOK * 1024 * 2); p.brin = (u16*)take((size_t)3 * NTOK * 512 * 2); p.hdir = (u16*)take((size_t)2 * NTOK * 512 * 2);
  p.cs1024 = (u16*)take((size_t)1024 * 2048 * 2); p.cs256 = (u16*)take((size_t)256 * 512 * 2);
  p.mods = (float*)take((size_t)2 * 5 * 9216 * 4); p.gate = (float*)take((size_t)NTOK * 16 * 4); p.rope = (float*)take((size_t)1024 * 32 * 2 * 4);
  p.lam = (float*)take(256); p.ctr = (unsigned*)take(BAR_TOTAL_WORDS * 4);
  if (off > ws_size) { fprintf(stderr, "kernel_launch: workspace too small: need %zu have %zu\n", off, ws_size); return; }
  if (hipMemsetAsync(p.ctr, 0, BAR_TOTAL_WORDS * 4, stream) != hipSuccess) { fprintf(stderr, "memset failed\n"); return; }
  void* args[] = {&p};
  hipError_t e = hipLaunchCooperativeKernel((const void*)fwd_megakernel, dim3(grid_blocks), dim3(512), args, LDS_BYTES, stream);
  if (e != hipSuccess) fprintf(stderr, "cooperative launch failed: %s (grid %d)\n", hipGetErrorString(e), grid_blocks);
}
```

Measured before the change: 2.262 ms.

## Fuse RMSNorm+modulation into residual GEMM epilogues via cross-tile row-sum exchange

The residual-add GEMM epilogues now also compute the following RMSNorm and modulation. Per-row sum-of-squares partials from the 4 column tiles are exchanged through a global buffer and a per-row-block spin counter, which removes the separate norm phases and their grid barriers. The gate projection columns are folded into the big input-projection GEMM as an extra tile column, and the initial copy of inputs into the output buffer is replaced by reading the inputs directly in the first layer. The cost is extra spin-wait coupling between tiles in the same row block, which can stall or deadlock if those tiles are not co-resident, plus more epilogue register and LDS pressure.

```diff
diff --git a/kernel.hip b/kernel.hip
--- a/kernel.hip
+++ b/kernel.hip
@@ -9,7 +9,7 @@
 typedef float f32x4 __attribute__((ext_vector_type(4)));
 #define LAS __attribute__((address_space(3)))
 
-constexpr int D = 1024, NTOK = 12288, NCTX = 8192, DFF = 2816, PIN = 4112, NBIG = 7680, ZLD = 3584, GBLD = 3072;
+constexpr int D = 1024, NTOK = 12288, NCTX = 8192, DFF = 2816, PIN = 4112, NBIG = 7936, ZLD = 3584, GBLD = 3072;
 constexpr int LDS_BYTES = 131072;
 #ifndef PROBE
 #define PROBE 0
@@ -24,7 +24,7 @@
   float* out;
   u16 *wt_ffn1_in, *wt_ffn1_out, *wt_ffn2_in, *wt_ffn2_out, *wt_big, *wt_br, *wt_out;
   u16 *u, *zA, *gb, *Yt, *brin, *hdir, *cs1024, *cs256;
-  float *mods, *gate, *rope, *lam;
+  float *mods, *gate, *rope, *lam, *part;
   unsigned* ctr;
 };
 
@@ -49,7 +49,8 @@
 #define XB_TOPGEN   3392
 #define XCD_BAR_WORDS 3456
 #define XB_CTR      3520
-#define BAR_TOTAL_WORDS 3584
+#define XB_PCNT     3584
+#define BAR_TOTAL_WORDS 4096
 #define XB_SPIN_CAP (1u << 18)
 __device__ __forceinline__ unsigned xb_ld(unsigned* p)              { return __hip_atomic_load(p, __ATOMIC_RELAXED, __HIP_MEMORY_SCOPE_AGENT); }
 __device__ __forceinline__ unsigned xb_add(unsigned* p, unsigned v) { return __hip_atomic_fetch_add(p, v, __ATOMIC_RELAXED, __HIP_MEMORY_SCOPE_AGENT); }
@@ -185,7 +186,7 @@
       PG8_STAGE(PG8_SB(1, 1), b3 + hstepB, voffB);
       PG8_WAIT_V(6); PG8_BAR; PG8_MMA(1, 1, At, B1); PG8_BAR;
     }
-    E(acc, cur, wr, wc, fr, fq);
+    if constexpr (!Epi::AFTER_DRAIN) E(acc, cur, wr, wc, fr, fq);
     if (!has_next) break;
 #pragma unroll
     for (int a = 0; a < 2; ++a)
@@ -200,6 +201,7 @@
   PG8_WAIT_V(0);
   if (wr == 0) PG8_BAR;
   PG8_BAR;
+  if constexpr (Epi::AFTER_DRAIN) E.fused(acc, cur, wr, wc, fr, fq, lds);
 #undef PG8_SA
 #undef PG8_SB
 #undef PG8_STAGE
@@ -234,6 +236,7 @@
 __device__ __forceinline__ bf16x4 pack4(float a, float b, float c, float d) { u32x2 o; o[0] = cvt_pk_bf16(a, b); o[1] = cvt_pk_bf16(c, d); return __builtin_bit_cast(bf16x4, o); }
 
 struct EpiSwiglu {
+  static constexpr bool AFTER_DRAIN = false;
   u16* h;
   __device__ __forceinline__ void operator()(const f32x4 (&acc)[2][2][4][2], const GUnit& u, int wr, int wc, int fr, int fq) const {
     const int row0 = u.pm * BM + wr * 64 + fr, col0 = u.pn * 128 + wc * 32 + fq * 8;
@@ -250,11 +253,22 @@
       }
   }
 };
-struct EpiResid {
-  float* x; const float* gatev; float coef;
-  __device__ __forceinline__ void operator()(const f32x4 (&acc)[2][2][4][2], const GUnit& u, int wr, int wc, int fr, int fq) const {
-    const int row0 = u.pm * BM + wr * 64 + fr, col0 = u.pn * BM + wc * 32 + fq * 8;
-    const float* gp = gatev + cond_of(u.pm * BM) * 9216 + col0;
+struct EpiResidNorm {
+  static constexpr bool AFTER_DRAIN = true;
+  const Params& p; int l, kind;
+  __device__ __forceinline__ void fused(f32x4 (&acc)[2][2][4][2], const GUnit& un, int wr, int wc, int fr, int fq, LAS unsigned char* lds) const {
+    const bool isout = kind == 8, fin = (kind == 11 && l == 1), firstres = (l == 0 && kind == 2);
+    const int use = l * 3 + (kind == 2 ? 0 : (isout ? 1 : 2)), nk = kind == 2 ? 1 : (isout ? 2 : 0), nl = kind == 11 ? l + 1 : l;
+    float* x = p.out; const float* xc = firstres ? p.x_prompt : p.out; const float* xl = firstres ? p.x_sample : p.out + (size_t)NCTX * D;
+    const float* gatev = p.mods + (size_t)l * 5 * 9216 + (isout ? 5 : (kind == 2 ? 2 : 8)) * 1024; const float coef = isout ? 1.0f : 0.5f;
+    u16* u = p.u; const float* gn = fin ? p.g_final : p.g_norm + ((size_t)nl * 3 + nk) * D; const float* mdn = fin ? p.mods : p.mods + (size_t)nl * 5 * 9216 + nk * 3 * 1024;
+    float* part = p.part + (size_t)use * 48 * 4 * 256; unsigned* cnt = p.ctr + XB_PCNT + use * 48;
+    const int tid = tid_opaque();
+    const int row0 = un.pm * BM + wr * 64 + fr, col0 = un.pn * BM + wc * 32 + fq * 8;
+    const int cond = cond_of(un.pm * BM);
+    const float* gp = gatev + cond * 9216 + col0;
+    const float* xs = (un.pm < 32) ? xc : xl - (size_t)NCTX * D;
+    LAS float* rp = (LAS float*)lds; LAS float* rs = rp + 1024;
     f32x4 g[2][2];
 #pragma unroll
     for (int bj = 0; bj < 2; ++bj)
@@ -263,25 +277,59 @@
 #pragma unroll
     for (int ai = 0; ai < 2; ++ai)
 #pragma unroll
-      for (int mp = 0; mp < 2; ++mp) {
-        f32x4 xv[2][2][2];
-#pragma unroll
-        for (int mm = 0; mm < 2; ++mm)
-#pragma unroll
-          for (int bj = 0; bj < 2; ++bj)
-#pragma unroll
-            for (int n = 0; n < 2; ++n) xv[mm][bj][n] = *(const f32x4*)(x + (size_t)(row0 + ai * HALF + (mp * 2 + mm) * 16) * D + col0 + bj * HALF + n * 4);
-#pragma unroll
-        for (int mm = 0; mm < 2; ++mm)
-#pragma unroll
-          for (int bj = 0; bj < 2; ++bj)
-#pragma unroll
-            for (int n = 0; n < 2; ++n) *(f32x4*)(x + (size_t)(row0 + ai * HALF + (mp * 2 + mm) * 16) * D + col0 + bj * HALF + n * 4) = xv[mm][bj][n] + g[bj][n] * acc[ai][bj][mp * 2 + mm][n];
+      for (int m = 0; m < 4; ++m) {
+        f32x4 xv[2][2];
+#pragma unroll
+        for (int bj = 0; bj < 2; ++bj)
+#pragma unroll
+          for (int n = 0; n < 2; ++n) xv[bj][n] = *(const f32x4*)(xs + (size_t)(row0 + ai * HALF + m * 16) * D + col0 + bj * HALF + n * 4);
+        float s = 0.f;
+#pragma unroll
+        for (int bj = 0; bj < 2; ++bj)
+#pragma unroll
+          for (int n = 0; n < 2; ++n) { const f32x4 xn = xv[bj][n] + g[bj][n] * acc[ai][bj][m][n]; acc[ai][bj][m][n] = xn;
+            s += xn[0] * xn[0] + xn[1] * xn[1] + xn[2] * xn[2] + xn[3] * xn[3];
+            if (!fin) *(f32x4*)(x + (size_t)(row0 + ai * HALF + m * 16) * D + col0 + bj * HALF + n * 4) = xn; }
+        s += __shfl_xor(s, 16); s += __shfl_xor(s, 32);
+        if (fq == 0) rp[(ai * HALF + wr * 64 + m * 16 + fr) * 4 + wc] = s;
       }
+    __syncthreads();
+    float* slot = part + (size_t)(un.pm * 4) * 256;
+    if (tid < 256) { const float t = (rp[tid * 4] + rp[tid * 4 + 1]) + (rp[tid * 4 + 2] + rp[tid * 4 + 3]);
+      __hip_atomic_store(slot + un.pn * 256 + tid, t, __ATOMIC_RELAXED, __HIP_MEMORY_SCOPE_AGENT); }
+    asm volatile("s_waitcnt vmcnt(0)" ::: "memory");
+    __syncthreads();
+    if (tid == 0) {
+      __hip_atomic_fetch_add(cnt + un.pm, 1u, __ATOMIC_RELAXED, __HIP_MEMORY_SCOPE_AGENT);
+      unsigned sp = 0;
+      while (__hip_atomic_load(cnt + un.pm, __ATOMIC_RELAXED, __HIP_MEMORY_SCOPE_AGENT) < 4u) { __builtin_amdgcn_s_sleep(1); if (++sp > (1u << 22)) break; }
+    }
+    __syncthreads();
+    if (tid < 256) { float t = 0.f;
+#pragma unroll
+      for (int q = 0; q < 4; ++q) t += __hip_atomic_load(slot + q * 256 + tid, __ATOMIC_RELAXED, __HIP_MEMORY_SCOPE_AGENT);
+      rs[tid] = rsqrtf(t * (1.f / 1024.f) + EPS); }
+    __syncthreads();
+    const float* md = mdn + cond * 9216 + col0; const float* gnp = gn + col0;
+    f32x4 gw[2][2], sh[2][2];
+#pragma unroll
+    for (int bj = 0; bj < 2; ++bj)
+#pragma unroll
+      for (int n = 0; n < 2; ++n) { gw[bj][n] = *(const f32x4*)(gnp + bj * HALF + n * 4);
+        if (!fin) { gw[bj][n] *= (1.f + *(const f32x4*)(md + 1024 + bj * HALF + n * 4)); sh[bj][n] = *(const f32x4*)(md + bj * HALF + n * 4); } }
+#pragma unroll
+    for (int ai = 0; ai < 2; ++ai)
+#pragma unroll
+      for (int m = 0; m < 4; ++m) { const int rl = ai * HALF + wr * 64 + m * 16 + fr; const float rstd = rs[rl]; const unsigned eo = (unsigned)((un.pm * BM + rl) * D + col0);
+#pragma unroll
+        for (int bj = 0; bj < 2; ++bj) {
+          if (fin) { *(f32x4*)(x + (eo + bj * HALF)) = acc[ai][bj][m][0] * rstd * gw[bj][0]; *(f32x4*)(x + (eo + bj * HALF + 4)) = acc[ai][bj][m][1] * rstd * gw[bj][1]; }
+          else *(bf16x8*)(u + (eo + bj * HALF)) = pack8(acc[ai][bj][m][0] * rstd * gw[bj][0] + sh[bj][0], acc[ai][bj][m][1] * rstd * gw[bj][1] + sh[bj][1]); } }
   }
 };
 struct EpiBig {
-  u16 *zA, *gb, *Yt; float* out; int l;
+  static constexpr bool AFTER_DRAIN = false;
+  u16 *zA, *gb, *Yt; float* out; int l; float* gate; const float* bmg;
   __device__ __forceinline__ void operator()(const f32x4 (&acc)[2][2][4][2], const GUnit& u, int wr, int wc, int fr, int fq) const {
     const int row0 = u.pm * BM + wr * 64 + fr; const int pn = u.pn; const int colw = wc * 32 + fq * 8;
 #pragma unroll
@@ -317,42 +365,52 @@
               for (int q = 0; q < 4; ++q) { v0[q] = sigmoidf_(v0[q]); v1[q] = sigmoidf_(v1[q]); }
             }
             *(bf16x8*)(zA + (size_t)row * ZLD + (c - 1024)) = pack8(v0, v1);
-          } else {
+          } else if (pn < 30) {
 #pragma unroll
             for (int q = 0; q < 4; ++q) { v0[q] = sigmoidf_(v0[q]); v1[q] = sigmoidf_(v1[q]); }
             *(bf16x8*)(gb + (size_t)row * GBLD + (c - 4608)) = pack8(v0, v1);
+          } else if (bj == 0 && wc == 0 && fq < 2) {
+#pragma unroll
+            for (int q = 0; q < 8; ++q) { const int j = fq * 8 + q; float a = (q < 4 ? v0[q] : v1[q - 4]) + bmg[l * 16 + j];
+              if ((j >> 2) & 1) a = fminf(a, 0.f) - log1pf(__expf(-fabsf(a)));
+              gate[(size_t)row * 16 + j] = a; }
           }
         }
       }
   }
 };
 struct EpiBranch {
+  static constexpr bool AFTER_DRAIN = false;
   float* tmp; const u16* gb; u16* merged;
   __device__ __forceinline__ void operator()(const f32x4 (&acc)[2][2][4][2], const GUnit& u, int wr, int wc, int fr, int fq) const {
     const int row0 = u.pm * BM + wr * 64 + fr, col0 = u.pn * BM + wc * 32 + fq * 8; const int br = u.aux;
 #pragma unroll
     for (int ai = 0; ai < 2; ++ai)
 #pragma unroll
-      for (int m = 0; m < 4; ++m) {
-        const int row = row0 + ai * HALF + m * 16;
-        bf16x8 g8[2]; f32x4 tv[2][2];
-#pragma unroll
-        for (int bj = 0; bj < 2; ++bj) { const int c = col0 + bj * HALF;
-          g8[bj] = *(const bf16x8*)(gb + (size_t)row * GBLD + br * D + c);
-          if (br > 0) { const float* tp = tmp + (size_t)row * D + c; tv[bj][0] = *(const f32x4*)tp; tv[bj][1] = *(const f32x4*)(tp + 4); } }
-#pragma unroll
-        for (int bj = 0; bj < 2; ++bj) { const int c = col0 + bj * HALF;
-          f32x4 r0, r1;
-#pragma unroll
-          for (int q = 0; q < 4; ++q) { r0[q] = bf2f((u16)g8[bj][q]) * acc[ai][bj][m][0][q]; r1[q] = bf2f((u16)g8[bj][q + 4]) * acc[ai][bj][m][1][q]; }
-          if (br > 0) { r0 += tv[bj][0]; r1 += tv[bj][1]; }
-          float* tp = tmp + (size_t)row * D + c;
-          if (br < 2) { *(f32x4*)tp = r0; *(f32x4*)(tp + 4) = r1; }
-          else *(bf16x8*)(merged + (size_t)row * D + c) = pack8(r0, r1); }
+      for (int mp = 0; mp < 2; ++mp) {
+        bf16x8 g8[2][2]; f32x4 tv[2][2][2];
+#pragma unroll
+        for (int mm = 0; mm < 2; ++mm)
+#pragma unroll
+          for (int bj = 0; bj < 2; ++bj) { const int row = row0 + ai * HALF + (mp * 2 + mm) * 16, c = col0 + bj * HALF;
+            g8[mm][bj] = *(const bf16x8*)(gb + (size_t)row * GBLD + br * D + c);
+            if (br > 0) { const float* tp = tmp + (size_t)row * D + c; tv[mm][bj][0] = *(const f32x4*)tp; tv[mm][bj][1] = *(const f32x4*)(tp + 4); } }
+#pragma unroll
+        for (int mm = 0; mm < 2; ++mm)
+#pragma unroll
+          for (int bj = 0; bj < 2; ++bj) { const int row = row0 + ai * HALF + (mp * 2 + mm) * 16, c = col0 + bj * HALF; const int m = mp * 2 + mm;
+            f32x4 r0, r1;
+#pragma unroll
+            for (int q = 0; q < 4; ++q) { r0[q] = bf2f((u16)g8[mm][bj][q]) * acc[ai][bj][m][0][q]; r1[q] = bf2f((u16)g8[mm][bj][q + 4]) * acc[ai][bj][m][1][q]; }
+            if (br > 0) { r0 += tv[mm][bj][0]; r1 += tv[mm][bj][1]; }
+            float* tp = tmp + (size_t)row * D + c;
+            if (br < 2) { *(f32x4*)tp = r0; *(f32x4*)(tp + 4) = r1; }
+            else *(bf16x8*)(merged + (size_t)row * D + c) = pack8(r0, r1); }
       }
   }
 };
 struct EpiFour {
+  static constexpr bool AFTER_DRAIN = false;
   u16* fo; float scale;
   __device__ __forceinline__ void operator()(const f32x4 (&acc)[2][2][4][2], const GUnit& u, int wr, int wc, int fr, int fq) const {
     const int row0 = u.pm + wr * 64 + fr, col0 = u.pn * BM + wc * 32 + fq * 8;
@@ -429,10 +487,11 @@
     p.mods[((size_t)l * 5 + ci) * 9216 + cb * 128 + cc] = s; }
 }
 
-__device__ void prep_seg(const Params& p, int l, int seg, LAS unsigned char* lds) {
+__device__ void prep_seg(const Params& p, int l, int seg, LAS unsigned char* lds, volatile LAS int* segdone) {
+  if (segdone[l * 2 + seg]) return;
   const int tid = tid_opaque(); LAS float* sm = (LAS float*)lds; LAS int* s_job = (LAS int*)(lds + 131072 - 16);
   const int qi = 8 + l * 2 + seg;
-  const int npre = seg ? 128 : (l == 0 ? 144 : 0), trofs = seg ? 528 : 0, ntr = seg ? 1104 : 528;
+  const int npre = seg ? 129 : (l == 0 ? 144 : 0), trofs = seg ? 528 : 0, ntr = seg ? 1104 : 528;
   const int trbase = npre, njobs = npre + ntr;
   int job;
   for (;;) {
@@ -440,8 +499,10 @@
     if (tid == 0) *s_job = (int)atomicAdd(p.ctr + XB_CTR + qi, 1u);
     __syncthreads();
     job = *s_job;
+    if (job >= njobs && tid == 0) segdone[l * 2 + seg] = 1;
     if (job >= trbase) break;
-    if (seg) wf_job(p, l, job, sm); else mods_job(p, job, sm);
+    if (seg && job == 128) { for (int i = tid; i < 16 * 1024; i += 512) { const int j = i >> 10, k = i & 1023; p.wt_big[(size_t)(7680 + j) * D + k] = f2bf(p.w_in[((size_t)l * D + k) * PIN + 4096 + j]); } }
+    else if (seg) wf_job(p, l, job, sm); else mods_job(p, job, sm);
   }
   if (job >= njobs) return;
   f32x4 r[8]; TrJob t;
@@ -453,6 +514,7 @@
     if (tid == 0) *s_job = (int)atomicAdd(p.ctr + XB_CTR + qi, 1u);
     __syncthreads();
     const int nextjob = *s_job; const TrJob cur = t;
+    if (nextjob >= njobs && tid == 0) segdone[l * 2 + seg] = 1;
     if (nextjob < njobs) { tr_decode(p, l, nextjob - trbase + trofs, t); tr_load(t, tid, r); }
 #pragma unroll
     for (int i = 0; i < 4; ++i) { const int unit = tid + i * 512, nn = unit >> 3, ch = unit & 7; bf16x8 o;
@@ -477,7 +539,6 @@
     p.cs256[i] = f2bf(s ? -sinpif(x) : cospif(x)); }
   for (int i = gtid; i < 1024 * 32; i += gn) { const int t = i >> 5, pp = i & 31; const float pos = pp < 16 ? (float)(t >> 6) : (float)(t & 63);
     const float inv = powf(10000.f, -(float)(pp & 15) / 16.f); float s, c; sincosf(pos * inv, &s, &c); p.rope[2 * i] = c; p.rope[2 * i + 1] = s; }
-  for (int i = gtid; i < NTOK * D / 4; i += gn) { const float4 v = (i < NCTX * D / 4) ? ((const float4*)p.x_prompt)[i] : ((const float4*)p.x_sample)[i - NCTX * D / 4]; ((float4*)p.out)[i] = v; }
 }
 
 __device__ __forceinline__ float wave_sum(float v) {
@@ -492,15 +553,17 @@
     for (int i = tid; i < 4096; i += 512) { const int k = i >> 2, q = i & 3; const float4 v = *(const float4*)(p.w_in + ((size_t)l * D + k) * PIN + 4096 + q * 4);
       LAS float* s = Wg + k * 16 + q * 4; s[0] = v.x; s[1] = v.y; s[2] = v.z; s[3] = v.w; }
     __syncthreads(); }
-  float* X = p.out;
+  float* X = p.out; const bool first = (l == 0 && which == 0);
+  const float* Xc = first ? p.x_prompt : X; const float* Xl = first ? p.x_sample : X + (size_t)NCTX * D;
+#define XROW(r) ((r) < NCTX ? Xc + (size_t)(r) * D : Xl + (size_t)((r) - NCTX) * D)
   f32x4 v[4], vn[4];
-  { const int rg0 = blockIdx.x; if (rg0 < NTOK / 8) { const float* xr = X + (size_t)(rg0 * 8 + wid) * D;
+  { const int rg0 = blockIdx.x; if (rg0 < NTOK / 8) { const float* xr = XROW(rg0 * 8 + wid);
 #pragma unroll
       for (int i = 0; i < 4; ++i) v[i] = *(const f32x4*)(xr + i * 256 + lane * 4); } }
   for (int rg = blockIdx.x; rg < NTOK / 8; rg += gridDim.x) {
     const int row = rg * 8 + wid; float* xr = X + (size_t)row * D;
     const int rgn = rg + gridDim.x;
-    if (rgn < NTOK / 8) { const float* xn = X + (size_t)(rgn * 8 + wid) * D;
+    if (rgn < NTOK / 8) { const float* xn = XROW(rgn * 8 + wid);
 #pragma unroll
       for (int i = 0; i < 4; ++i) vn[i] = *(const f32x4*)(xn + i * 256 + lane * 4); }
     float ss = 0.f;
@@ -836,39 +899,38 @@
   LAS unsigned char* lds = (LAS unsigned char*)shm_;
   cg::grid_group grid = cg::this_grid();
   const int G = gridDim.x, c = blockIdx.x;
-  __shared__ uint4 xb_words;
+  __shared__ uint4 xb_words; __shared__ int s_segdone[4];
   if (threadIdx.x == 0) xb_words = make_uint4(0u, 0u, 0u, 0u);
+  if (threadIdx.x < 4) s_segdone[threadIdx.x] = 0;
   __syncthreads();
   const XcdBarrier xb = xcd_barrier_post(p.ctr, (volatile LAS unsigned*)&xb_words);
 #define GSYNC() xcd_barrier(xb)
   if (p.out == nullptr) grid.sync();
   for (int ph = 0; ph < 25; ++ph) {
     const int l = ph == 0 ? 0 : (ph - 1) / 12, kind = ph == 0 ? -1 : (ph - 1) - l * 12;
+    if (kind == 3 || kind == 9 || (kind == 0 && l == 1)) continue;
     const float* md = p.mods + (size_t)l * 5 * 9216;
     int hl = -1, hs = 0;
     if (kind == -1) { phase0(p, lds); hl = 0; hs = 0; }
-    else if (kind == 0 || kind == 3 || kind == 9) {
-      const int k = kind == 0 ? 0 : (kind == 3 ? 1 : 2);
-      norm_phase(p, l, k, lds);
-      if (kind == 0 && l == 1) { hl = 1; hs = 0; }
-      if (kind == 3) { hl = l; hs = 1; }
-    } else if (kind == 1 || kind == 10) {
+    else if (kind == 0) norm_phase(p, 0, 0, lds);
+    else if (kind == 1 || kind == 10) {
       TileSched S{p.u, kind == 1 ? p.wt_ffn1_in : p.wt_ffn2_in, D, D, 48, 22, G, c}; EpiSwiglu E{p.zA}; gemm_phase(lds, D, D, D, S, E);
       if (kind == 1) { hl = l; hs = 1; } else if (l == 0) { hl = 1; hs = 0; }
     } else if (kind == 2 || kind == 11 || kind == 8) {
       const bool isout = kind == 8; const int Kd = isout ? D : DFF;
-      TileSched S{isout ? p.u : p.zA, isout ? p.wt_out : (kind == 2 ? p.wt_ffn1_out : p.wt_ffn2_out), Kd, Kd, 48, 4, G, c};
-      EpiResid E{p.out, md + (isout ? 5 : (kind == 2 ? 2 : 8)) * 1024, isout ? 1.0f : 0.5f}; gemm_phase(lds, Kd, Kd, Kd, S, E);
+      TileSched S{isout ? p.hdir : p.zA, isout ? p.wt_out : (kind == 2 ? p.wt_ffn1_out : p.wt_ffn2_out), Kd, Kd, 48, 4, G, c};
+      EpiResidNorm E{p, l, kind};
+      gemm_phase(lds, Kd, Kd, Kd, S, E);
       if (kind == 2) { hl = l; hs = 1; } else if (l == 0) { hl = 1; hs = 0; }
-    } else if (kind == 4) { TileSched S{p.u, p.wt_big, D, D, 48, 30, G, c}; EpiBig E{p.zA, p.gb, p.Yt, p.out, l}; gemm_phase(lds, D, D, D, S, E); }
+    } else if (kind == 4) { TileSched S{p.u, p.wt_big, D, D, 48, 31, G, c}; EpiBig E{p.zA, p.gb, p.Yt, p.out, l, p.gate, p.b_mgate}; gemm_phase(lds, D, D, D, S, E); }
     else if (kind == 5) mixers_phase(p, l, l, lds);
     else if (kind == 6) mpost_phase(p, l);
-    else { BranchSched S{p.brin, p.wt_br, G, c}; EpiBranch E{(float*)p.zA, p.gb, p.u}; gemm_phase(lds, 512, 512, 512, S, E); if (l == 0) { hl = 1; hs = 0; } }
-    if (hl >= 0) prep_seg(p, hl, hs, lds);
+    else { BranchSched S{p.brin, p.wt_br, G, c}; EpiBranch E{(float*)p.zA, p.gb, p.hdir}; gemm_phase(lds, 512, 512, 512, S, E); if (l == 0) { hl = 1; hs = 0; } }
+    if (hl >= 0) prep_seg(p, hl, hs, lds, (volatile LAS int*)s_segdone);
     GSYNC();
   }
-  norm_phase(p, 0, 3, lds);
-}
+}
+
 
 extern "C" void kernel_launch(void* const* d_in, const int* in_sizes, int n_in, void* d_out, int out_size, void* d_ws, size_t ws_size, hipStream_t stream) {
   static int grid_blocks = 0;
@@ -896,7 +958,7 @@
   p.Yt = (u16*)take((size_t)NTOK * 1024 * 2); p.brin = (u16*)take((size_t)3 * NTOK * 512 * 2); p.hdir = (u16*)take((size_t)2 * NTOK * 512 * 2);
   p.cs1024 = (u16*)take((size_t)1024 * 2048 * 2); p.cs256 = (u16*)take((size_t)256 * 512 * 2);
   p.mods = (float*)take((size_t)2 * 5 * 9216 * 4); p.gate = (float*)take((size_t)NTOK * 16 * 4); p.rope = (float*)take((size_t)1024 * 32 * 2 * 4);
-  p.lam = (float*)take(256); p.ctr = (unsigned*)take(BAR_TOTAL_WORDS * 4);
+  p.lam = (float*)take(256); p.part = (float*)take((size_t)6 * 48 * 4 * 256 * 4); p.ctr = (unsigned*)take(BAR_TOTAL_WORDS * 4);
   if (off > ws_size) { fprintf(stderr, "kernel_launch: workspace too small: need %zu have %zu\n", off, ws_size); return; }
   if (hipMemsetAsync(p.ctr, 0, BAR_TOTAL_WORDS * 4, stream) != hipSuccess) { fprintf(stderr, "memset failed\n"); return; }
   void* args[] = {&p};
```

Measured after the change: 2.128 ms. -5.9%, faster.
